# Kernel tuning notes

Hardware: AMD Instinct MI355X
Metric: run time of the kernel (lower is better)

Reference implementation:

```python
"""Hybrid causal decoder trunk, DEPTH layers over all SEQ positions.

Even layers: one combined input projection whose columns feed two parallel mixers,
  A = chunked causal gMLP spatial gating (4 channel groups x 128, chunks of 128 positions)
  B = RWKV-7 time mixing (8 heads x 64, data-dependent decay, vector-valued delta-rule state)
  outputs concatenated -> one output projection.
Odd layers: C = dilated sliding-window attention (16 heads x 64, NoPE), every head uses the
  three (window, dilation) patterns (128,1), (512,4), (2048,16) with keys gathered by stride,
  the three partial attentions combined weighted by their softmax denominators.
Every layer: pre-RMSNorm mixer + residual, then pre-RMSNorm gated FFN with causal depthwise
conv (width 3) between up-projection and activation + residual. Final RMSNorm.
Input x: (BATCH, SEQ, D_MODEL) float32. Output: (BATCH, SEQ, D_MODEL).
"""
import jax, jax.numpy as jnp
from jax import lax
import numpy as np

D_MODEL = 1024
BATCH = 1
SEQ = 16384
DEPTH = 2

N_EVEN = (DEPTH + 1) // 2
N_ODD = DEPTH // 2

A_WIDTH = D_MODEL // 2
A_GROUP = 128
A_GROUPS = A_WIDTH // A_GROUP
A_CHUNK = 128
LN_EPS = 1e-5
B_WIDTH = D_MODEL // 2
B_HEAD = 64
B_HEADS = B_WIDTH // B_HEAD
LORA_W = 64
LORA_A = 64
LORA_G = 128
GN_EPS = 64e-5
SHIFT_W = 3 * B_WIDTH + LORA_W + LORA_A + LORA_G
EVEN_IN = 2 * A_WIDTH + SHIFT_W
C_HEAD = 64
C_HEADS = D_MODEL // C_HEAD
C_PATTERNS = ((128, 1), (512, 4), (2048, 16))
Q_BLOCK = 128
NEG_INF = -1e30
D_FF = 2816
CONV_WIDTH = 3
RMS_EPS = 1e-6


def rmsnorm(x, g):
    xf = x.astype(jnp.float32)
    y = xf * lax.rsqrt(jnp.mean(xf * xf, axis=-1, keepdims=True) + RMS_EPS)
    return (y * g.astype(jnp.float32)).astype(x.dtype)


def shift_prev(h):
    return jnp.pad(h, ((0, 0), (1, 0), (0, 0)))[:, :-1]


def chunked_spatial_gating(u, v, ln_g, ln_b, w_s, b_s):
    bsz, t_len, _ = v.shape
    vf = v.astype(jnp.float32)
    mean = jnp.mean(vf, axis=-1, keepdims=True)
    var = jnp.mean(jnp.square(vf - mean), axis=-1, keepdims=True)
    vn = (vf - mean) * lax.rsqrt(var + LN_EPS) * ln_g.astype(jnp.float32) + ln_b.astype(jnp.float32)
    vc = vn.reshape(bsz, t_len // A_CHUNK, A_CHUNK, A_GROUPS, A_GROUP)
    causal = jnp.tril(jnp.ones((A_CHUNK, A_CHUNK), jnp.float32))
    mixed = jnp.einsum('gts,bnsgc->bntgc', w_s.astype(jnp.float32) * causal, vc)
    mixed = mixed + b_s.astype(jnp.float32).T[None, None, :, :, None]
    return u * mixed.reshape(bsz, t_len, A_WIDTH).astype(u.dtype)


def rwkv7_time_mix(p, mu, w0, w2, a0, a2, g2, k_k, k_a, r_k, gn_g, gn_b):
    bsz, t_len, _ = p.shape
    p = p + (shift_prev(p) - p) * mu
    cuts = np.cumsum([B_WIDTH, B_WIDTH, B_WIDTH, LORA_W, LORA_A])
    r, k, v, lw, la, lg = jnp.split(p, [int(c) for c in cuts], axis=-1)
    w = -jax.nn.softplus(-(w0 + jnp.tanh(lw) @ w2)) - 0.5
    decay = jnp.exp(-jnp.exp(w.astype(jnp.float32)))
    a = jax.nn.sigmoid(a0 + la @ a2)
    g = jax.nn.sigmoid(lg) @ g2

    def heads(z):
        return z.reshape(bsz, t_len, B_HEADS, B_HEAD).astype(jnp.float32)

    kk = heads(k * k_k)
    kk = kk * lax.rsqrt(jnp.maximum(jnp.sum(kk * kk, -1, keepdims=True), 1e-24))
    k = k * (1.0 + (a - 1.0) * k_a)
    rh, kh, vh, ah, wh = heads(r), heads(k), heads(v), heads(a), decay.reshape(bsz, t_len, B_HEADS, B_HEAD)

    def step(S, inp):
        r_t, w_t, k_t, v_t, kk_t, a_t = inp
        sa = jnp.einsum('bhvk,bhk->bhv', S, -kk_t)
        S = (S * w_t[:, :, None, :] + sa[..., None] * (kk_t * a_t)[:, :, None, :]
             + v_t[..., None] * k_t[:, :, None, :])
        return S, jnp.einsum('bhvk,bhk->bhv', S, r_t)

    tm = lambda z: jnp.swapaxes(z, 0, 1)
    S0 = jnp.zeros((bsz, B_HEADS, B_HEAD, B_HEAD), jnp.float32)
    _, o = lax.scan(step, S0, (tm(rh), tm(wh), tm(kh), tm(vh), tm(kk), tm(ah)))
    o = tm(o)
    mean = jnp.mean(o, -1, keepdims=True)
    var = jnp.mean(jnp.square(o - mean), -1, keepdims=True)
    o = ((o - mean) * lax.rsqrt(var + GN_EPS) * gn_g.reshape(B_HEADS, B_HEAD).astype(jnp.float32)
         + gn_b.reshape(B_HEADS, B_HEAD).astype(jnp.float32))
    bonus = jnp.sum(rh * kh * r_k.astype(jnp.float32), -1, keepdims=True) * vh
    out = (o + bonus).reshape(bsz, t_len, B_WIDTH).astype(p.dtype)
    return out * g


def dilated_attention(q, k, v):
    bsz, t_len = q.shape[:2]
    qf = q.astype(jnp.float32) * (C_HEAD ** -0.5)
    kf = k.astype(jnp.float32)
    vf = v.astype(jnp.float32)

    def block(t0):
        qb = lax.dynamic_slice_in_dim(qf, t0, Q_BLOCK, axis=1)
        i = t0 + jnp.arange(Q_BLOCK)
        outs, lses = [], []
        for window, dil in C_PATTERNS:
            j = jnp.arange(window // dil + 1)
            pos = i[:, None] - dil * j[None, :]
            valid = pos >= 0
            idx = jnp.maximum(pos, 0)
            kg = jnp.take(kf, idx, axis=1)
            vg = jnp.take(vf, idx, axis=1)
            s = jnp.einsum('bihd,bijhd->bhij', qb, kg)
            s = jnp.where(valid[None, None], s, NEG_INF)
            lse = jax.nn.logsumexp(s, axis=-1)
            pr = jnp.exp(s - lse[..., None])
            outs.append(jnp.einsum('bhij,bijhd->bihd', pr, vg))
            lses.append(lse)
        wts = jax.nn.softmax(jnp.stack(lses), axis=0)
        wts = jnp.transpose(wts, (0, 1, 3, 2))[..., None]
        return jnp.sum(wts * jnp.stack(outs), axis=0)

    starts = jnp.arange(t_len // Q_BLOCK) * Q_BLOCK
    ob = lax.map(block, starts)
    out = jnp.swapaxes(ob, 0, 1).reshape(bsz, t_len, C_HEADS * C_HEAD)
    return out.astype(q.dtype)


def conv_glu_ffn(h, w_up, conv_w, conv_b, w_down):
    z = h @ w_up
    z1 = shift_prev(z)
    z2 = shift_prev(z1)
    z = conv_w[0] * z2 + conv_w[1] * z1 + conv_w[2] * z + conv_b
    gate, val = jnp.split(z, 2, axis=-1)
    return (jax.nn.silu(gate) * val) @ w_down


def setup_inputs(seed: int = 0) -> dict:
    key = jax.random.key(seed)
    cnt = [0]

    def nk():
        cnt[0] += 1
        return jax.random.fold_in(key, cnt[0])

    def nrm(shape, scale):
        return scale * jax.random.normal(nk(), shape, jnp.float32)

    def gain(shape):
        return 1.0 + 0.02 * jax.random.normal(nk(), shape, jnp.float32)

    def unif(shape, lo, hi):
        return jax.random.uniform(nk(), shape, jnp.float32, lo, hi)

    D, E, O = D_MODEL, N_EVEN, N_ODD
    return {
        "x": nrm((BATCH, SEQ, D), 1.0),
        "ev_norm": gain((E, D)),
        "ev_w_in": nrm((E, D, EVEN_IN), D ** -0.5),
        "ev_ln_g": gain((E, A_WIDTH)),
        "ev_ln_b": nrm((E, A_WIDTH), 0.02),
        "ev_w_s": nrm((E, A_GROUPS, A_CHUNK, A_CHUNK), A_CHUNK ** -0.5),
        "ev_b_s": gain((E, A_GROUPS, A_CHUNK)),
        "ev_mu": unif((E, SHIFT_W), 0.0, 1.0),
        "ev_w0": unif((E, B_WIDTH), -6.5, -1.5),
        "ev_w2": nrm((E, LORA_W, B_WIDTH), 0.5 * LORA_W ** -0.5),
        "ev_a0": nrm((E, B_WIDTH), 0.1),
        "ev_a2": nrm((E, LORA_A, B_WIDTH), 0.5 * LORA_A ** -0.5),
        "ev_g2": nrm((E, LORA_G, B_WIDTH), LORA_G ** -0.5),
        "ev_k_k": 0.85 + nrm((E, B_WIDTH), 0.02),
        "ev_k_a": gain((E, B_WIDTH)),
        "ev_r_k": nrm((E, B_HEADS, B_HEAD), 0.1),
        "ev_gn_g": gain((E, B_WIDTH)),
        "ev_gn_b": nrm((E, B_WIDTH), 0.02),
        "ev_w_out": nrm((E, D, D), D ** -0.5),
        "od_norm": gain((O, D)),
        "od_w_qkv": nrm((O, D, 3 * D), D ** -0.5),
        "od_w_out": nrm((O, D, D), D ** -0.5),
        "ff_norm": gain((DEPTH, D)),
        "ff_w_up": nrm((DEPTH, D, 2 * D_FF), D ** -0.5),
        "ff_conv_w": nrm((DEPTH, CONV_WIDTH, 2 * D_FF), CONV_WIDTH ** -0.5),
        "ff_conv_b": nrm((DEPTH, 2 * D_FF), 0.02),
        "ff_w_down": nrm((DEPTH, D_FF, D), D_FF ** -0.5),
        "final_norm": gain((D,)),
    }


def reference(x, ev_norm, ev_w_in, ev_ln_g, ev_ln_b, ev_w_s, ev_b_s, ev_mu, ev_w0, ev_w2,
              ev_a0, ev_a2, ev_g2, ev_k_k, ev_k_a, ev_r_k, ev_gn_g, ev_gn_b, ev_w_out,
              od_norm, od_w_qkv, od_w_out, ff_norm, ff_w_up, ff_conv_w, ff_conv_b, ff_w_down,
              final_norm):
    bsz, t_len, _ = x.shape
    for layer in range(DEPTH):
        j = layer // 2
        if layer % 2 == 0:
            h = rmsnorm(x, ev_norm[j])
            p = h @ ev_w_in[j]
            y_a = chunked_spatial_gating(p[..., :A_WIDTH], p[..., A_WIDTH:2 * A_WIDTH],
                                         ev_ln_g[j], ev_ln_b[j], ev_w_s[j], ev_b_s[j])
            y_b = rwkv7_time_mix(p[..., 2 * A_WIDTH:], ev_mu[j], ev_w0[j], ev_w2[j], ev_a0[j],
                                 ev_a2[j], ev_g2[j], ev_k_k[j], ev_k_a[j], ev_r_k[j],
                                 ev_gn_g[j], ev_gn_b[j])
            x = x + jnp.concatenate([y_a, y_b], axis=-1) @ ev_w_out[j]
        else:
            h = rmsnorm(x, od_norm[j])
            qkv = (h @ od_w_qkv[j]).reshape(bsz, t_len, 3, C_HEADS, C_HEAD)
            y = dilated_attention(qkv[:, :, 0], qkv[:, :, 1], qkv[:, :, 2])
            x = x + y @ od_w_out[j]
        x = x + conv_glu_ffn(rmsnorm(x, ff_norm[layer]), ff_w_up[layer], ff_conv_w[layer],
                             ff_conv_b[layer], ff_w_down[layer])
    return rmsnorm(x, final_norm)
```

## Files before the change

### kernel.hip

```cpp
#include <hip/hip_runtime.h>
#include <hip/hip_cooperative_groups.h>
#include <cstdio>
#include <cstdint>
namespace cg = cooperative_groups;
namespace pg8 {
#define PG8_LAS __attribute__((address_space(3)))
typedef unsigned short bf16_t;
typedef short bf16x8 __attribute__((ext_vector_type(8)));
typedef float f32x4 __attribute__((ext_vector_type(4)));
typedef unsigned u32x4 __attribute__((ext_vector_type(4)));
constexpr int BM = 256, BK = 64, HALF = 128, HTB = HALF * BK * 2  , STAGE_BYTES = 8 * HTB, NXCD = 8, WGM = 8;

__host__ __device__ __forceinline__ int lds_byte(int r, int c) { const int st = (r >> 4) * 2 + (c >> 5), rr = r & 15, cc = c & 31, ob = rr * 64 + cc * 2; return st * 1024 + (ob ^ (((ob >> 9) & 1) << 5)); }
__host__ __device__ __forceinline__ void stage_rc(int b, int& R, int& C) { const int st = b / 1024, sb = b % 1024, swz = sb ^ (((sb >> 9) & 1) << 5); R = (st >> 1) * 16 + swz / 64; C = (st & 1) * 32 + (swz % 64) / 2; }
__host__ __device__ __forceinline__ int perm32(int rho) { const int n = rho >> 4, i = rho & 15; return 8 * (i >> 2) + 4 * n + (i & 3); }

struct Unit { int pm, pn; };
struct Gemm { const bf16_t* A; const bf16_t* Bt; int M, N, K; long tA, hA, tB, hB; int remapA; };

struct StaticOrder {
    int nM, nN, nwg, G, c;
    __host__ __device__ void init(int M, int N, int G_, int c_) { nM = M / BM; nN = N / BM; nwg = nM * nN; G = G_; c = c_; }
    __host__ __device__ void init2(int nM_, int nN_, int G_, int c_) { nM = nM_; nN = nN_; nwg = nM * nN; G = G_; c = c_; }
    __host__ __device__ bool next(int i, Unit& u) const {
        const long L = (long)i * G + c; if (L >= nwg) return false;
        int wgid = (int)L; { const int q = nwg / NXCD, r = nwg % NXCD, xcd = wgid % NXCD, off = wgid / NXCD; wgid = (xcd < r ? xcd * (q + 1) : r * (q + 1) + (xcd - r) * q) + off; }
        const int nig = WGM * nN, gid = wgid / nig, fm = gid * WGM, gsz = (nM - fm) < WGM ? (nM - fm) : WGM;
        u.pm = fm + ((wgid % nig) % gsz); u.pn = (wgid % nig) / gsz; return true;
    }
    __device__ __forceinline__ void a_ready(const Unit&) const {}
    __device__ __forceinline__ void done(const Unit&) const {}
};

__device__ __forceinline__ unsigned cvt_pk_bf16(float lo, float hi) { unsigned r; asm volatile("v_cvt_pk_bf16_f32 %0, %1, %2" : "=v"(r) : "v"(lo), "v"(hi)); return r; }
typedef float f32x2 __attribute__((ext_vector_type(2)));
__device__ __forceinline__ f32x2 gelu_pk(f32x2 v) {
    const f32x2 av = __builtin_elementwise_abs(v), d = av * 0.2316418882f + 1.0f;
    f32x2 t; t.x = __builtin_amdgcn_rcpf(d.x); t.y = __builtin_amdgcn_rcpf(d.y);
    f32x2 q = t * 0.5307027145f + (-0.7265760135f); q = q * t + 0.7107068705f; q = q * t + (-0.142248368f); q = q * t + 0.127414796f; q = q * t;
    const f32x2 s = (v * v) * (-0.72134752044f);
    f32x2 e; e.x = __builtin_amdgcn_exp2f(s.x); e.y = __builtin_amdgcn_exp2f(s.y);
    const f32x2 m = v * (q * e), r = v - m;
    f32x2 o; o.x = v.x < 0.f ? m.x : r.x; o.y = v.y < 0.f ? m.y : r.y; return o;
}

template <int ACT  > struct EpiBf16 {
    static constexpr bool PERM = true, AFTER_DRAIN = false; static_assert(ACT == 0 || ACT == 1, "EpiBf16: ACT is 0 (none) or 1 (gelu_pk)");
    bf16_t* O; int ldc; const float* bias; int split_cols; size_t split_stride; float scale0;
    __device__ __forceinline__ void operator()(const f32x4 (&acc)[2][2][4][2], const Unit& u, int wr, int wc, int fr, int fq) const {
        const int row0 = u.pm * BM + wr * 64 + fr; int colt = u.pn * BM; bf16_t* base = O;
        float sc = 1.f; if (split_cols) { const int t = colt / split_cols; base += (size_t)t * split_stride; colt -= t * split_cols; if (t == 0) sc = scale0; }
        const int col0 = colt + wc * 32 + 8 * fq, bcol0 = u.pn * BM + wc * 32 + 8 * fq;
        f32x4 bv[2][2];
#pragma unroll
        for (int bj = 0; bj < 2; ++bj)
#pragma unroll
            for (int n = 0; n < 2; ++n) bv[bj][n] = bias ? *(const f32x4*)(bias + bcol0 + bj * HALF + 4 * n) : (f32x4){0.f, 0.f, 0.f, 0.f};
#pragma unroll
        for (int ai = 0; ai < 2; ++ai)
#pragma unroll
            for (int m = 0; m < 4; ++m) { bf16_t* rowp = base + (size_t)(row0 + ai * HALF + m * 16) * ldc + col0;
#pragma unroll
                for (int bj = 0; bj < 2; ++bj) { f32x4 v0 = acc[ai][bj][m][0] + bv[bj][0], v1 = acc[ai][bj][m][1] + bv[bj][1];
                    if (ACT == 1) { f32x2 a = gelu_pk((f32x2){v0[0], v0[1]}), b = gelu_pk((f32x2){v0[2], v0[3]}), c = gelu_pk((f32x2){v1[0], v1[1]}), d = gelu_pk((f32x2){v1[2], v1[3]});
                        v0 = (f32x4){a.x, a.y, b.x, b.y}; v1 = (f32x4){c.x, c.y, d.x, d.y}; }
                    v0 = v0 * sc; v1 = v1 * sc; u32x4 w; w.x = cvt_pk_bf16(v0[0], v0[1]); w.y = cvt_pk_bf16(v0[2], v0[3]); w.z = cvt_pk_bf16(v1[0], v1[1]); w.w = cvt_pk_bf16(v1[2], v1[3]);
                    *(u32x4*)(rowp + bj * HALF) = w; } }
    }
};

template <class Epi, class Sched, bool ALIGN_EPI = false, bool SP2 = false>
__device__ __forceinline__ void gemm_phase(PG8_LAS unsigned char* lds, const Gemm g, const Sched& S, const Epi& E) {
    const int tid = threadIdx.x, wid = __builtin_amdgcn_readfirstlane(tid >> 6), lane = tid & 63, wr = wid >> 2, wc = wid & 3, fr = lane & 15, fq = lane >> 4;
    const int K = g.K, nt = K / BK;
    unsigned voffA[2], voffB[2];
#pragma unroll
    for (int i = 0; i < 2; ++i) { int R, C; stage_rc(tid * 16 + i * 8192, R, C); const int Rb = Epi::PERM ? ((R & ~31) + perm32(R & 31)) : R;
        const int Ra = g.remapA ? (R - (R >= 64 ? 2 : 0)) : R; voffA[i] = (unsigned)(Ra * K + C) * 2u; voffB[i] = (unsigned)(Rb * K + C) * 2u; }
    const size_t kstep = (size_t)(BK * 2);
    const size_t hA = (size_t)g.hA, hB = (size_t)g.hB, tA = (size_t)g.tA, tB = (size_t)g.tB;
    const unsigned ldsw = (unsigned)wid * 1024u;
    const int aoff = lds_byte(wr * 64 + fr, fq * 8), boff = lds_byte(wc * 32 + fr, fq * 8);
#define PG8_SA(b, h) (((b) * 2 + (h)) * HTB)
#define PG8_SB(b, h) ((4 + (b) * 2 + (h)) * HTB)
#define PG8_STAGE(bufoff, gbase, voff) do { _Pragma("unroll") for (int _i = 0; _i < 2; ++_i) \
        __builtin_amdgcn_global_load_lds((const unsigned*)((const char*)(gbase) + (voff)[_i]), (PG8_LAS unsigned*)(lds + (bufoff) + ldsw + _i * 8192), 16, 0, 0); } while (0)
#define PG8_LDA(dst, b, h) do { _Pragma("unroll") for (int m = 0; m < 4; ++m) _Pragma("unroll") for (int k = 0; k < 2; ++k) dst[m][k] = *(const PG8_LAS bf16x8*)(lds + PG8_SA(b, h) + aoff + m * 2048 + k * 1024); } while (0)
#define PG8_LDB(dst, b, h) do { _Pragma("unroll") for (int n = 0; n < 2; ++n) _Pragma("unroll") for (int k = 0; k < 2; ++k) dst[n][k] = *(const PG8_LAS bf16x8*)(lds + PG8_SB(b, h) + boff + n * 2048 + k * 1024); } while (0)
#define PG8_MMA(ai, bj, At, Bt) do { __builtin_amdgcn_s_setprio(1); _Pragma("unroll") for (int m = 0; m < 4; ++m) _Pragma("unroll") for (int n = 0; n < 2; ++n) _Pragma("unroll") for (int k = 0; k < 2; ++k) \
        acc[ai][bj][m][n] = __builtin_amdgcn_mfma_f32_16x16x32_bf16(Bt[n][k], At[m][k], acc[ai][bj][m][n], 0, 0, 0); __builtin_amdgcn_s_setprio(0); } while (0)
#define PG8_WAIT_V(n) asm volatile("s_waitcnt vmcnt(" #n ")" ::: "memory")
#define PG8_WAIT_L(n) asm volatile("s_waitcnt lgkmcnt(" #n ")" ::: "memory")
#define PG8_BAR __builtin_amdgcn_s_barrier()
#define PG8_SCHED __builtin_amdgcn_sched_barrier(0)
    Unit cur, nxt; int ui = 0;
    if (!S.next(0, cur)) return;
    f32x4 acc[2][2][4][2];
#pragma unroll
    for (int a = 0; a < 2; ++a)
#pragma unroll
        for (int b = 0; b < 2; ++b)
#pragma unroll
            for (int m = 0; m < 4; ++m)
#pragma unroll
                for (int n = 0; n < 2; ++n) acc[a][b][m][n] = (f32x4){0.f, 0.f, 0.f, 0.f};
    bf16x8 At[4][2], B0[2][2], B1[2][2];
    const char* cA = (const char*)g.A + (size_t)cur.pm * tA; const char* cB = (const char*)g.Bt + (size_t)cur.pn * tB;
    S.a_ready(cur);
    if constexpr (SP2) {
        PG8_STAGE(PG8_SB(0, 0), cB, voffB); PG8_STAGE(PG8_SB(0, 1), cB + hB, voffB); PG8_STAGE(PG8_SA(0, 0), cA, voffA); PG8_STAGE(PG8_SA(0, 1), cA + hA, voffA);
        if (wr == 1) PG8_BAR;
        PG8_WAIT_V(2); PG8_BAR;
        PG8_STAGE(PG8_SB(1, 0), cB + kstep, voffB); PG8_STAGE(PG8_SA(1, 0), cA + kstep, voffA); PG8_STAGE(PG8_SB(1, 1), cB + hB + kstep, voffB);
        PG8_WAIT_V(6); PG8_BAR;
    } else {
        PG8_STAGE(PG8_SB(0, 0), cB, voffB); PG8_STAGE(PG8_SA(0, 0), cA, voffA); PG8_STAGE(PG8_SB(0, 1), cB + hB, voffB); PG8_STAGE(PG8_SA(0, 1), cA + hA, voffA);
        if (wr == 1) PG8_BAR;
        PG8_WAIT_V(4); PG8_BAR;
        PG8_STAGE(PG8_SB(1, 0), cB + kstep, voffB); PG8_STAGE(PG8_SA(1, 0), cA + kstep, voffA); PG8_STAGE(PG8_SB(1, 1), cB + hB + kstep, voffB);
        PG8_WAIT_V(6); PG8_BAR;
    }
    for (;;) {
        const bool has_next = S.next(ui + 1, nxt);
        const char* nA = has_next ? (const char*)g.A + (size_t)nxt.pm * tA : cA; const char* nB = has_next ? (const char*)g.Bt + (size_t)nxt.pn * tB : cB;
        for (int t = 0; t < nt; t += 2) {
            const bool last = (t == nt - 2);
            const char* a1 = cA + (size_t)(t + 1) * kstep;
            const char* a2 = last ? nA : cA + (size_t)(t + 2) * kstep; const char* b2 = last ? nB : cB + (size_t)(t + 2) * kstep;
            const char* a3 = a2 + kstep; const char* b3 = b2 + kstep;
            if (last && has_next) S.a_ready(nxt);
            if constexpr (SP2) {
            PG8_LDB(B0, 0, 0); PG8_LDB(B1, 0, 1); PG8_SCHED; PG8_LDA(At, 0, 0); PG8_STAGE(PG8_SA(1, 1), a1 + hA, voffA);
            PG8_WAIT_V(8); PG8_WAIT_L(0); PG8_BAR; PG8_MMA(0, 0, At, B0); PG8_MMA(0, 1, At, B1); PG8_BAR; PG8_SCHED;
            PG8_LDA(At, 0, 1); PG8_STAGE(PG8_SB(0, 0), b2, voffB); PG8_STAGE(PG8_SB(0, 1), b2 + hB, voffB); PG8_STAGE(PG8_SA(0, 0), a2, voffA);
            PG8_WAIT_V(8); PG8_WAIT_L(0); PG8_BAR; PG8_MMA(1, 0, At, B0); PG8_MMA(1, 1, At, B1); PG8_BAR; PG8_SCHED;
            PG8_LDB(B0, 1, 0); PG8_LDB(B1, 1, 1); PG8_SCHED; PG8_LDA(At, 1, 0); PG8_STAGE(PG8_SA(0, 1), a2 + hA, voffA);
            PG8_WAIT_V(8); PG8_WAIT_L(0); PG8_BAR; PG8_MMA(0, 0, At, B0); PG8_MMA(0, 1, At, B1); PG8_BAR; PG8_SCHED;
            PG8_LDA(At, 1, 1); PG8_STAGE(PG8_SB(1, 0), b3, voffB); PG8_STAGE(PG8_SB(1, 1), b3 + hB, voffB); PG8_STAGE(PG8_SA(1, 0), a3, voffA);
            PG8_WAIT_V(8); PG8_WAIT_L(0); PG8_BAR; PG8_MMA(1, 0, At, B0); PG8_MMA(1, 1, At, B1); PG8_BAR; PG8_SCHED;
            } else {
            PG8_LDB(B0, 0, 0); PG8_SCHED; PG8_LDA(At, 0, 0); PG8_STAGE(PG8_SA(1, 1), a1 + hA, voffA);
            PG8_WAIT_L(8); PG8_BAR; PG8_WAIT_L(0); PG8_MMA(0, 0, At, B0); PG8_BAR; PG8_SCHED;
            PG8_LDB(B1, 0, 1); PG8_STAGE(PG8_SB(0, 0), b2, voffB);
            PG8_BAR; PG8_WAIT_L(0); PG8_MMA(0, 1, At, B1); PG8_BAR;
            PG8_LDA(At, 0, 1); PG8_STAGE(PG8_SA(0, 0), a2, voffA);
            PG8_BAR; PG8_WAIT_L(0); PG8_MMA(1, 0, At, B0); PG8_BAR; PG8_SCHED;
            PG8_STAGE(PG8_SB(0, 1), b2 + hB, voffB);
            PG8_WAIT_V(6); PG8_BAR; PG8_MMA(1, 1, At, B1); PG8_BAR;
            PG8_LDB(B0, 1, 0); PG8_SCHED; PG8_LDA(At, 1, 0); PG8_STAGE(PG8_SA(0, 1), a2 + hA, voffA);
            PG8_WAIT_L(8); PG8_BAR; PG8_WAIT_L(0); PG8_MMA(0, 0, At, B0); PG8_BAR; PG8_SCHED;
            PG8_LDB(B1, 1, 1); PG8_STAGE(PG8_SB(1, 0), b3, voffB);
            PG8_BAR; PG8_WAIT_L(0); PG8_MMA(0, 1, At, B1); PG8_BAR;
            PG8_LDA(At, 1, 1); PG8_STAGE(PG8_SA(1, 0), a3, voffA);
            PG8_BAR; PG8_WAIT_L(0); PG8_MMA(1, 0, At, B0); PG8_BAR; PG8_SCHED;
            PG8_STAGE(PG8_SB(1, 1), b3 + hB, voffB);
            PG8_WAIT_V(6); PG8_BAR; PG8_MMA(1, 1, At, B1); PG8_BAR;
            }
        }
        if constexpr (ALIGN_EPI) { if (wr == 0) PG8_BAR; }
        if constexpr (!Epi::AFTER_DRAIN) { E(acc, cur, wr, wc, fr, fq); S.done(cur); }
        if (!has_next) break;
#pragma unroll
        for (int a = 0; a < 2; ++a)
#pragma unroll
            for (int b = 0; b < 2; ++b)
#pragma unroll
                for (int m = 0; m < 4; ++m)
#pragma unroll
                    for (int n = 0; n < 2; ++n) acc[a][b][m][n] = (f32x4){0.f, 0.f, 0.f, 0.f};
        cur = nxt; cA = nA; cB = nB; ++ui;
        if constexpr (ALIGN_EPI) { if (wr == 1) PG8_BAR; }
    }
    PG8_WAIT_V(0);
    if constexpr (!ALIGN_EPI) { if (wr == 0) PG8_BAR; }
    PG8_BAR;
    if constexpr (Epi::AFTER_DRAIN) { E.fused(acc, cur, wr, wc, fr, fq, lds, wid, lane); S.done(cur); }
#undef PG8_SA
#undef PG8_SB
#undef PG8_STAGE
#undef PG8_LDA
#undef PG8_LDB
#undef PG8_MMA
#undef PG8_WAIT_V
#undef PG8_WAIT_L
#undef PG8_BAR
#undef PG8_SCHED
}
}
namespace pg8 {
template <int N> __device__ __forceinline__ float row_ror(float v) {
    const int iv = __builtin_bit_cast(int, v);
    const int a = __builtin_amdgcn_update_dpp(0, iv, 0x110 + N, 0xf, 0xf, true);
    const int b = __builtin_amdgcn_update_dpp(0, iv, 0x100 + (16 - N), 0xf, 0xf, true);
    return __builtin_bit_cast(float, a | b);
}
}
namespace pg8 {
struct EpiRes {
    static constexpr bool PERM = false, AFTER_DRAIN = false;
    const float* base; float* out; int ldc;
    __device__ __forceinline__ void operator()(const f32x4 (&acc)[2][2][4][2], const Unit& u, int wr, int wc, int fr, int fq) const {
        const int col0 = u.pn * BM + wc * 32 + 4 * fq;
#pragma unroll
        for (int ai = 0; ai < 2; ++ai)
#pragma unroll
            for (int m = 0; m < 4; ++m) { const size_t off = (size_t)(u.pm * BM + ai * HALF + wr * 64 + m * 16 + fr) * ldc + col0;
#pragma unroll
                for (int bj = 0; bj < 2; ++bj)
#pragma unroll
                    for (int n = 0; n < 2; ++n) { const f32x4 b = *(const f32x4*)(base + off + bj * HALF + n * 16); *(f32x4*)(out + off + bj * HALF + n * 16) = b + acc[ai][bj][m][n]; } }
    }
};
struct EpiConvGlu {
    static constexpr bool PERM = false, AFTER_DRAIN = false;
    bf16_t* O; const float* cw; const float* cb; int M;
    __device__ __forceinline__ void operator()(const f32x4 (&acc)[2][2][4][2], const Unit& u, int wr, int wc, int fr, int fq) const {
        const int lane = fq * 16 + fr;
        const int src1 = fq * 16 + ((fr + 15) & 15), src2 = fq * 16 + ((fr + 14) & 15);
#pragma unroll
        for (int ai = 0; ai < 2; ++ai) {
            const int pb = 248 * u.pm + 62 * (2 * ai + wr) - 2;
#pragma unroll
            for (int n = 0; n < 2; ++n) {
                const int jg = 128 * u.pn + 32 * wc + 16 * n + 4 * fq;
                const f32x4 g0 = *(const f32x4*)(cw + jg), g1 = *(const f32x4*)(cw + 5632 + jg), g2 = *(const f32x4*)(cw + 2 * 5632 + jg), gb = *(const f32x4*)(cb + jg);
                const f32x4 v0 = *(const f32x4*)(cw + 2816 + jg), v1 = *(const f32x4*)(cw + 5632 + 2816 + jg), v2 = *(const f32x4*)(cw + 2 * 5632 + 2816 + jg), vb = *(const f32x4*)(cb + 2816 + jg);
                f32x4 pg1, pg2, pv1, pv2;
#pragma unroll
                for (int m = 0; m < 4; ++m) {
                    f32x4 zg = acc[ai][0][m][n], zv = acc[ai][1][m][n];
                    const int pos = pb + 16 * m + fr;
                    if (pos < 0) { zg = (f32x4){0.f, 0.f, 0.f, 0.f}; zv = zg; }
                    f32x4 rg1, rg2, rv1, rv2;
#pragma unroll
                    for (int e = 0; e < 4; ++e) { rg1[e] = row_ror<1>(zg[e]); rg2[e] = row_ror<2>(zg[e]); rv1[e] = row_ror<1>(zv[e]); rv2[e] = row_ror<2>(zv[e]); }
                    f32x4 zg1, zg2, zv1, zv2;
                    if (m == 0) { zg1 = rg1; zg2 = rg2; zv1 = rv1; zv2 = rv2; }
                    else {
#pragma unroll
                        for (int e = 0; e < 4; ++e) { zg1[e] = fr >= 1 ? rg1[e] : pg1[e]; zg2[e] = fr >= 2 ? rg2[e] : pg2[e]; zv1[e] = fr >= 1 ? rv1[e] : pv1[e]; zv2[e] = fr >= 2 ? rv2[e] : pv2[e]; }
                    }
                    pg1 = rg1; pg2 = rg2; pv1 = rv1; pv2 = rv2;
                    const f32x4 cg = g0 * zg2 + g1 * zg1 + g2 * zg + gb;
                    const f32x4 cv = v0 * zv2 + v1 * zv1 + v2 * zv + vb;
                    f32x4 a;
#pragma unroll
                    for (int e = 0; e < 4; ++e) a[e] = cg[e] / (1.0f + __expf(-cg[e])) * cv[e];
                    if ((16 * m + fr) >= 2 && pos < M) {
                        typedef unsigned u32x2 __attribute__((ext_vector_type(2)));
                        u32x2 w; w.x = cvt_pk_bf16(a[0], a[1]); w.y = cvt_pk_bf16(a[2], a[3]);
                        *(u32x2*)(O + (size_t)pos * 2816 + jg) = w;
                    }
                }
            }
        }
        (void)lane;
    }
};
}
#define LAS __attribute__((address_space(3)))
typedef unsigned short bf16;
typedef float f32x4 __attribute__((ext_vector_type(4)));
typedef short bf16x8 __attribute__((ext_vector_type(8)));
typedef unsigned v4u __attribute__((ext_vector_type(4)));
typedef unsigned v2u __attribute__((ext_vector_type(2)));
constexpr int NWAVES = 8;
constexpr int M = 16384, D = 1024, EIN = 2816, FF = 2816, FF2 = 5632, NQKV = 3072, BW = 512;
constexpr size_t MiB = 1u << 20;
constexpr size_t WS_W2T = 1 * MiB, WS_A2T = WS_W2T + 65536, WS_G2T = WS_A2T + 65536, WS_BS = WS_G2T + 131072;
constexpr size_t WS_WA = 2 * MiB, WS_WB = 13 * MiB, WS_XN = 20 * MiB, WS_GEN = 52 * MiB, WS_END = 256 * MiB;
constexpr size_t WS_P = WS_GEN, WS_LD = WS_GEN + 88 * MiB, WS_KK = WS_LD + 32 * MiB, WS_BB = WS_KK + 16 * MiB, WS_KP = WS_BB + 16 * MiB, WS_RR = WS_KP + 16 * MiB, WS_VV = WS_RR + 16 * MiB;
static_assert(WS_VV + 16 * MiB <= WS_END, "ws map");
constexpr size_t WS_QKV = WS_GEN, WS_VT1 = WS_GEN + 96 * MiB, WS_VT4 = WS_VT1 + 32 * MiB, WS_VT16 = WS_VT4 + 32 * MiB;
static_assert(WS_VT16 + 33 * MiB <= WS_END, "ws map");
constexpr int LDS_BYTES = 147456;

__device__ __forceinline__ float bf2f(unsigned short v) { return __uint_as_float(((unsigned)v) << 16); }
typedef float f32x2_t __attribute__((ext_vector_type(2))); typedef __bf16 bf16x2_t __attribute__((ext_vector_type(2)));
__device__ __forceinline__ unsigned pk2(float lo, float hi) { f32x2_t v = {lo, hi}; bf16x2_t b = __builtin_convertvector(v, bf16x2_t); return __builtin_bit_cast(unsigned, b); }
__device__ __forceinline__ unsigned f2bf(float f) { return pk2(f, f) & 0xffffu; }
__device__ __forceinline__ float wave_sum(float v) {
#pragma unroll
    for (int o = 1; o < 64; o <<= 1) v += __shfl_xor(v, o);
    return v;
}
__device__ __forceinline__ float dpp_row_shr(float v, int n) {
    const int iv = __builtin_bit_cast(int, v); int r;
    switch (n) { case 1: r = __builtin_amdgcn_update_dpp(0, iv, 0x111, 0xf, 0xf, true); break; case 2: r = __builtin_amdgcn_update_dpp(0, iv, 0x112, 0xf, 0xf, true); break;
                 case 4: r = __builtin_amdgcn_update_dpp(0, iv, 0x114, 0xf, 0xf, true); break; default: r = __builtin_amdgcn_update_dpp(0, iv, 0x118, 0xf, 0xf, true); break; }
    return __builtin_bit_cast(float, r);
}
__device__ __forceinline__ float wave_sum_uniform(float v) {
    v += dpp_row_shr(v, 1); v += dpp_row_shr(v, 2); v += dpp_row_shr(v, 4); v += dpp_row_shr(v, 8);
    v += __builtin_bit_cast(float, __builtin_amdgcn_update_dpp(0, __builtin_bit_cast(int, v), 0x142, 0xa, 0xf, false));
    v += __builtin_bit_cast(float, __builtin_amdgcn_update_dpp(0, __builtin_bit_cast(int, v), 0x143, 0xc, 0xf, false));
    return __builtin_bit_cast(float, __builtin_amdgcn_readlane(__builtin_bit_cast(int, v), 63));
}
#define MFMA16(a, b, c) __builtin_amdgcn_mfma_f32_16x16x32_bf16((a), (b), (c), 0, 0, 0)

__device__ __forceinline__ void transpose_item(const float* W, int K, int N, bf16* WT, LAS float* scr, int item, int lane) {
    const int nblk = N / 32, kb = item / nblk, nb = item % nblk, k0 = 64 * kb, n0 = 32 * nb;
#pragma unroll 8
    for (int i = 0; i < 32; ++i) { const int kk = 2 * i + (lane >> 5); scr[kk * 33 + (lane & 31)] = W[(size_t)(k0 + kk) * N + n0 + (lane & 31)]; }
    asm volatile("s_waitcnt lgkmcnt(0)" ::: "memory");
    const int c = lane & 7;
#pragma unroll
    for (int j = 0; j < 4; ++j) { const int n = (lane >> 3) + 8 * j; const LAS float* s = scr + (8 * c) * 33 + n;
        v4u o; o.x = pk2(s[0 * 33], s[1 * 33]); o.y = pk2(s[2 * 33], s[3 * 33]); o.z = pk2(s[4 * 33], s[5 * 33]); o.w = pk2(s[6 * 33], s[7 * 33]);
        *(v4u*)(WT + (size_t)(n0 + n) * K + k0 + 8 * c) = o; }
    asm volatile("s_waitcnt lgkmcnt(0)" ::: "memory");
}
__device__ __forceinline__ void rms_row_to_bf16(const float* xrow, const float* gain, bf16* orow, int lane) {
    const f32x4* xr = (const f32x4*)xrow + lane; const f32x4* gr = (const f32x4*)gain + lane;
    f32x4 v[4]; float s = 0.f;
#pragma unroll
    for (int j = 0; j < 4; ++j) { v[j] = xr[64 * j]; s += (v[j].x * v[j].x + v[j].y * v[j].y) + (v[j].z * v[j].z + v[j].w * v[j].w); }
    const float rstd = 1.0f / sqrtf(wave_sum(s) * (1.f / D) + 1e-6f);
    v2u* o8 = (v2u*)orow + lane;
#pragma unroll
    for (int j = 0; j < 4; ++j) { const f32x4 g = gr[64 * j]; v2u w; w.x = pk2(v[j].x * rstd * g.x, v[j].y * rstd * g.y); w.y = pk2(v[j].z * rstd * g.z, v[j].w * rstd * g.w); o8[64 * j] = w; }
}
__device__ __forceinline__ void rms_row_inplace(float* xrow, const float* gain, int lane) {
    f32x4* xr = (f32x4*)xrow + lane; const f32x4* gr = (const f32x4*)gain + lane;
    f32x4 v[4]; float s = 0.f;
#pragma unroll
    for (int j = 0; j < 4; ++j) { v[j] = xr[64 * j]; s += (v[j].x * v[j].x + v[j].y * v[j].y) + (v[j].z * v[j].z + v[j].w * v[j].w); }
    const float rstd = 1.0f / sqrtf(wave_sum(s) * (1.f / D) + 1e-6f);
#pragma unroll
    for (int j = 0; j < 4; ++j) { const f32x4 g = gr[64 * j]; xr[64 * j] = v[j] * rstd * g; }
}
__device__ __forceinline__ void norm_phase(LAS unsigned char* lds, int gw, int NGW, int wave, int lane, const float* x, const float* gain, bf16* XN,
                                           const float* W1, int K1, int N1, bf16* W1t, const float* W2, int K2, int N2, bf16* W2t) {
    LAS float* scr = (LAS float*)(lds + wave * 16384);
    const int I1 = (K1 / 64) * (N1 / 32), I2 = (K2 / 64) * (N2 / 32);
    for (int it = gw; it < I1 + I2; it += NGW) {
        if (it < I1) transpose_item(W1, K1, N1, W1t, scr, it, lane); else transpose_item(W2, K2, N2, W2t, scr, it - I1, lane);
    }
    for (int m = gw; m < M; m += NGW) rms_row_to_bf16(x + (size_t)m * D, gain, XN + (size_t)m * D, lane);
}

__device__ __forceinline__ void gmlp_item(LAS unsigned char* lds, int item, int tid, int wave, int lane, const bf16* P, const float* ln_g, const float* ln_b,
                                          const float* w_s, const float* b_s, bf16* Y) {
    const int chunk = item >> 2, g = item & 3, t0 = chunk * 128;
    LAS bf16* Wm = (LAS bf16*)lds;
    LAS bf16* Vt = (LAS bf16*)(lds + 128 * 136 * 2);
    for (int i = 0; i < 16; ++i) {
        const int s = wave * 16 + i;
        const v4u raw = *(const v4u*)(P + (size_t)(t0 + s) * EIN + 512 + lane * 8);
        float v[8];
        v[0] = __uint_as_float(raw.x << 16); v[1] = __uint_as_float(raw.x & 0xffff0000u); v[2] = __uint_as_float(raw.y << 16); v[3] = __uint_as_float(raw.y & 0xffff0000u);
        v[4] = __uint_as_float(raw.z << 16); v[5] = __uint_as_float(raw.z & 0xffff0000u); v[6] = __uint_as_float(raw.w << 16); v[7] = __uint_as_float(raw.w & 0xffff0000u);
        float sum = 0.f;
#pragma unroll
        for (int e = 0; e < 8; ++e) sum += v[e];
        const float mean = wave_sum(sum) * (1.f / 512.f);
        float q = 0.f;
#pragma unroll
        for (int e = 0; e < 8; ++e) { v[e] -= mean; q += v[e] * v[e]; }
        const float rstd = 1.0f / sqrtf(wave_sum(q) * (1.f / 512.f) + 1e-5f);
        if ((lane >> 4) == g) {
#pragma unroll
            for (int e = 0; e < 8; ++e) { const int c = (lane & 15) * 8 + e, ch = g * 128 + c; Vt[c * 136 + s] = (bf16)f2bf(v[e] * rstd * ln_g[ch] + ln_b[ch]); }
        }
    }
    for (int idx = tid; idx < 128 * 32; idx += 512) {
        const int t = idx >> 5, s4 = (idx & 31) * 4;
        const f32x4 w = *(const f32x4*)(w_s + ((size_t)g * 128 + t) * 128 + s4);
        v2u o; o.x = pk2(s4 + 0 <= t ? w.x : 0.f, s4 + 1 <= t ? w.y : 0.f); o.y = pk2(s4 + 2 <= t ? w.z : 0.f, s4 + 3 <= t ? w.w : 0.f);
        *(LAS v2u*)(Wm + t * 136 + s4) = o;
    }
    __syncthreads();
    const int r = lane & 15, q4 = lane >> 4;
    f32x4 acc[8];
#pragma unroll
    for (int ct = 0; ct < 8; ++ct) acc[ct] = (f32x4){0.f, 0.f, 0.f, 0.f};
    const int nks = (16 * wave + 15) / 32 + 1;
    for (int ks = 0; ks < nks; ++ks) {
        const bf16x8 af = *(const LAS bf16x8*)(Wm + (16 * wave + r) * 136 + ks * 32 + q4 * 8);
#pragma unroll
        for (int ct = 0; ct < 8; ++ct) { const bf16x8 bfr = *(const LAS bf16x8*)(Vt + (16 * ct + r) * 136 + ks * 32 + q4 * 8); acc[ct] = MFMA16(af, bfr, acc[ct]); }
    }
#pragma unroll
    for (int ct = 0; ct < 8; ++ct)
#pragma unroll
        for (int e = 0; e < 4; ++e) {
            const int t = 16 * wave + 4 * q4 + e, c = 16 * ct + r;
            const float mixed = acc[ct][e] + b_s[g * 128 + t];
            const float u = bf2f(P[(size_t)(t0 + t) * EIN + g * 128 + c]);
            Y[(size_t)(t0 + t) * D + g * 128 + c] = (bf16)f2bf(u * mixed);
        }
    __syncthreads();
}

struct RwkvW { const float *mu, *w0, *a0, *k_k, *k_a, *r_k; const bf16 *w2t, *a2t, *g2t; };
__device__ __forceinline__ float shifted(const bf16* P, int t, int col, float mu) {
    const float cur = bf2f(P[(size_t)t * EIN + col]); const float prev = t > 0 ? bf2f(P[(size_t)(t - 1) * EIN + col]) : 0.f; return cur + (prev - cur) * mu;
}
__device__ __forceinline__ void rwkv_prep_item(LAS unsigned char* lds, int item, int tid, int wave, int lane, const bf16* P, const RwkvW& W,
                                               float* LD, bf16* KK, bf16* BB, bf16* KP, bf16* RR, bf16* VV, bf16* GG, float* BS) {
    const int t0 = item * 64;
    LAS bf16* Xl = (LAS bf16*)lds;
    for (int idx = tid; idx < 64 * 256; idx += 512) {
        const int t = idx >> 8, j = idx & 255;
        const float ps = shifted(P, t0 + t, 1024 + 1536 + j, W.mu[1536 + j]);
        const float val = j < 64 ? tanhf(ps) : (j < 128 ? ps : 1.0f / (1.0f + __expf(-ps)));
        Xl[t * 264 + j] = (bf16)f2bf(val);
    }
    __syncthreads();
    const int h = wave, r = lane & 15, q4 = lane >> 4;
    for (int tt = 0; tt < 4; ++tt) {
        f32x4 aW[4], aA[4], aG[4];
#pragma unroll
        for (int ct = 0; ct < 4; ++ct) { aW[ct] = (f32x4){0.f, 0.f, 0.f, 0.f}; aA[ct] = aW[ct]; aG[ct] = aW[ct]; }
#pragma unroll
        for (int ks = 0; ks < 2; ++ks) {
            const bf16x8 xw = *(const LAS bf16x8*)(Xl + (16 * tt + r) * 264 + ks * 32 + q4 * 8);
            const bf16x8 xa = *(const LAS bf16x8*)(Xl + (16 * tt + r) * 264 + 64 + ks * 32 + q4 * 8);
#pragma unroll
            for (int ct = 0; ct < 4; ++ct) {
                const bf16x8 yw = *(const bf16x8*)(W.w2t + (size_t)(h * 64 + 16 * ct + r) * 64 + ks * 32 + q4 * 8);
                const bf16x8 ya = *(const bf16x8*)(W.a2t + (size_t)(h * 64 + 16 * ct + r) * 64 + ks * 32 + q4 * 8);
                aW[ct] = MFMA16(xw, yw, aW[ct]); aA[ct] = MFMA16(xa, ya, aA[ct]);
            }
        }
#pragma unroll
        for (int ks = 0; ks < 4; ++ks) {
            const bf16x8 xg = *(const LAS bf16x8*)(Xl + (16 * tt + r) * 264 + 128 + ks * 32 + q4 * 8);
#pragma unroll
            for (int ct = 0; ct < 4; ++ct) {
                const bf16x8 yg = *(const bf16x8*)(W.g2t + (size_t)(h * 64 + 16 * ct + r) * 128 + ks * 32 + q4 * 8);
                aG[ct] = MFMA16(xg, yg, aG[ct]);
            }
        }
#pragma unroll
        for (int e = 0; e < 4; ++e) {
            const int t = t0 + 16 * tt + 4 * q4 + e;
            float kkr[4], av[4]; float ss = 0.f, bon = 0.f;
#pragma unroll
            for (int ct = 0; ct < 4; ++ct) {
                const int c = h * 64 + 16 * ct + r;
                const float r_ = shifted(P, t, 1024 + c, W.mu[c]);
                const float k_ = shifted(P, t, 1024 + 512 + c, W.mu[512 + c]);
                const float v_ = shifted(P, t, 1024 + 1024 + c, W.mu[1024 + c]);
                const float xw = -(W.w0[c] + aW[ct][e]);
                const float sp = xw > 20.f ? xw : log1pf(__expf(xw));
                const float wv = -sp - 0.5f;
                const float ld = -__expf(wv);
                const float a = 1.0f / (1.0f + __expf(-(W.a0[c] + aA[ct][e])));
                const float kr = k_ * W.k_k[c];
                const float kp = k_ * (1.0f + (a - 1.0f) * W.k_a[c]);
                kkr[ct] = kr; av[ct] = a; ss += kr * kr; bon += r_ * kp * W.r_k[c];
                const size_t o = (size_t)t * BW + c;
                LD[o] = ld; KP[o] = (bf16)f2bf(kp); RR[o] = (bf16)f2bf(r_); VV[o] = (bf16)f2bf(v_); GG[o] = (bf16)f2bf(aG[ct][e]);
            }
#pragma unroll
            for (int o = 1; o < 16; o <<= 1) { ss += __shfl_xor(ss, o); bon += __shfl_xor(bon, o); }
            const float inv = 1.0f / sqrtf(fmaxf(ss, 1e-24f));
#pragma unroll
            for (int ct = 0; ct < 4; ++ct) {
                const int c = h * 64 + 16 * ct + r; const size_t o = (size_t)t * BW + c;
                const float kk = kkr[ct] * inv;
                KK[o] = (bf16)f2bf(kk); BB[o] = (bf16)f2bf(kk * av[ct]);
            }
            if (r == 0) BS[(size_t)t * 8 + h] = bon;
        }
    }
    __syncthreads();
}

struct ScanRegs { unsigned short kk[8], bb[8], kp[8], rr[8], vv[8]; float ld[8]; };
__device__ __forceinline__ void scan_load(ScanRegs& R, int t0, int hc, int hv, const float* LD, const bf16* KK, const bf16* BB, const bf16* KP, const bf16* RR, const bf16* VV) {
#pragma unroll
    for (int i = 0; i < 8; ++i) { const size_t o = (size_t)(t0 + i) * BW;
        R.kk[i] = KK[o + hc]; R.bb[i] = BB[o + hc]; R.kp[i] = KP[o + hc]; R.rr[i] = RR[o + hc]; R.ld[i] = LD[o + hc]; R.vv[i] = VV[o + hv]; }
}
__device__ __forceinline__ void rwkv_scan_wave(int gwv, int lane, const float* LD, const bf16* KK, const bf16* BB, const bf16* KP, const bf16* RR, const bf16* VV, float* OSC) {
    const int h = gwv >> 6, v = gwv & 63, hc = h * 64 + lane, hv = h * 64 + v;
    float S = 0.f;
    ScanRegs cur, nxt;
    scan_load(cur, 0, hc, hv, LD, KK, BB, KP, RR, VV);
    for (int t0 = 0; t0 < M; t0 += 8) {
        const int tn = (t0 + 8 < M) ? t0 + 8 : t0;
        scan_load(nxt, tn, hc, hv, LD, KK, BB, KP, RR, VV);
#pragma unroll
        for (int i = 0; i < 8; ++i) {
            const float kk = bf2f(cur.kk[i]), bb = bf2f(cur.bb[i]), kp = bf2f(cur.kp[i]), rr = bf2f(cur.rr[i]), vv = bf2f(cur.vv[i]);
            const float dec = __expf(cur.ld[i]);
            const float sa = wave_sum_uniform(S * kk);
            S = S * dec - sa * bb + vv * kp;
            const float o = wave_sum_uniform(S * rr);
            if (lane == 0) OSC[(size_t)(t0 + i) * BW + hv] = o;
        }
        cur = nxt;
    }
}
__device__ __forceinline__ void rwkv_out_row(int t, int lane, const float* OSC, const float* BS, const bf16* VV, const bf16* GG, const float* gn_g, const float* gn_b, bf16* Y) {
    const int c0 = lane * 8;
    const f32x4 o0 = *(const f32x4*)(OSC + (size_t)t * BW + c0), o1 = *(const f32x4*)(OSC + (size_t)t * BW + c0 + 4);
    float v[8] = {o0.x, o0.y, o0.z, o0.w, o1.x, o1.y, o1.z, o1.w};
    float s = 0.f;
#pragma unroll
    for (int e = 0; e < 8; ++e) s += v[e];
    s += __shfl_xor(s, 1); s += __shfl_xor(s, 2); s += __shfl_xor(s, 4);
    const float mean = s * (1.f / 64.f);
    float q = 0.f;
#pragma unroll
    for (int e = 0; e < 8; ++e) { v[e] -= mean; q += v[e] * v[e]; }
    q += __shfl_xor(q, 1); q += __shfl_xor(q, 2); q += __shfl_xor(q, 4);
    const float rstd = 1.0f / sqrtf(q * (1.f / 64.f) + 64e-5f);
    const float bon = BS[(size_t)t * 8 + (lane >> 3)];
    const v4u vraw = *(const v4u*)(VV + (size_t)t * BW + c0), graw = *(const v4u*)(GG + (size_t)t * BW + c0);
    const unsigned vr[4] = {vraw.x, vraw.y, vraw.z, vraw.w}, gr[4] = {graw.x, graw.y, graw.z, graw.w};
    float outv[8];
#pragma unroll
    for (int e = 0; e < 8; ++e) {
        const float vv = (e & 1) ? __uint_as_float(vr[e >> 1] & 0xffff0000u) : __uint_as_float(vr[e >> 1] << 16);
        const float gg = (e & 1) ? __uint_as_float(gr[e >> 1] & 0xffff0000u) : __uint_as_float(gr[e >> 1] << 16);
        outv[e] = (v[e] * rstd * gn_g[c0 + e] + gn_b[c0 + e] + bon * vv) * gg;
    }
    v4u w; w.x = pk2(outv[0], outv[1]); w.y = pk2(outv[2], outv[3]); w.z = pk2(outv[4], outv[5]); w.w = pk2(outv[6], outv[7]);
    *(v4u*)(Y + (size_t)t * D + 512 + c0) = w;
}

__device__ __forceinline__ void vtrans_item(LAS unsigned char* lds, int item, int tid, const bf16* QKV, bf16* VT1, bf16* VT4, bf16* VT16) {
    const int h = item >> 6, blk = item & 63, t0 = blk * 256;
    LAS bf16* Vl = (LAS bf16*)lds;
#pragma unroll
    for (int i = 0; i < 4; ++i) { const int idx = tid + 512 * i, t = idx >> 3, ch = idx & 7;
        *(LAS v4u*)(Vl + t * 72 + ch * 8) = *(const v4u*)(QKV + (size_t)(t0 + t) * NQKV + 2048 + h * 64 + ch * 8); }
    __syncthreads();
#pragma unroll
    for (int i = 0; i < 4; ++i) {
        const int idx = tid + 512 * i, half = idx & 1, dd = (idx >> 1) & 63;
        { const int nbl = idx >> 7; unsigned short e[8];
#pragma unroll
          for (int k = 0; k < 8; ++k) e[k] = Vl[(16 * nbl + 8 * half + k) * 72 + dd];
          v4u o; o.x = e[0] | ((unsigned)e[1] << 16); o.y = e[2] | ((unsigned)e[3] << 16); o.z = e[4] | ((unsigned)e[5] << 16); o.w = e[6] | ((unsigned)e[7] << 16);
          *(v4u*)(VT1 + ((((size_t)h * 1024 + 16 * blk + nbl) * 64 + dd) * 16 + 8 * half)) = o; }
        { const int nbl = (idx >> 7) & 3, c4 = idx >> 9; unsigned short e[8];
#pragma unroll
          for (int k = 0; k < 8; ++k) e[k] = Vl[(4 * (16 * nbl + 8 * half + k) + c4) * 72 + dd];
          v4u o; o.x = e[0] | ((unsigned)e[1] << 16); o.y = e[2] | ((unsigned)e[3] << 16); o.z = e[4] | ((unsigned)e[5] << 16); o.w = e[6] | ((unsigned)e[7] << 16);
          *(v4u*)(VT4 + (((((size_t)h * 4 + c4) * 256 + 4 * blk + nbl) * 64 + dd) * 16 + 8 * half)) = o; }
        { const int c16 = idx >> 7; unsigned short e[8];
#pragma unroll
          for (int k = 0; k < 8; ++k) e[k] = Vl[(16 * (8 * half + k) + c16) * 72 + dd];
          v4u o; o.x = e[0] | ((unsigned)e[1] << 16); o.y = e[2] | ((unsigned)e[3] << 16); o.z = e[4] | ((unsigned)e[5] << 16); o.w = e[6] | ((unsigned)e[7] << 16);
          *(v4u*)(VT16 + (((((size_t)h * 16 + c16) * 64 + blk) * 64 + dd) * 16 + 8 * half)) = o; }
    }
    __syncthreads();
}

struct AttnFrags { bf16x8 ka0, ka1, kb0, kb1, vf[4]; };
template <int DIL>
__device__ __forceinline__ void attn_load(AttnFrags& f, const bf16* Kb, const bf16* VTc, int cp, int nb, int kA, int r, int q4) {
    constexpr int NB16 = M / DIL / 16;
    int posA = cp + DIL * (nb + kA), posB = posA + 4 * DIL;
    posA = posA < 0 ? 0 : (posA > M - 1 ? M - 1 : posA); posB = posB < 0 ? 0 : (posB > M - 1 ? M - 1 : posB);
    f.ka0 = *(const bf16x8*)(Kb + (size_t)posA * NQKV); f.ka1 = *(const bf16x8*)(Kb + (size_t)posA * NQKV + 32);
    f.kb0 = *(const bf16x8*)(Kb + (size_t)posB * NQKV); f.kb1 = *(const bf16x8*)(Kb + (size_t)posB * NQKV + 32);
    int bi = (nb >> 4) + (q4 >> 1); bi = bi < 0 ? 0 : (bi > NB16 - 1 ? NB16 - 1 : bi);
    const bf16* vp = VTc + ((size_t)bi * 64 + r) * 16 + 8 * (q4 & 1);
#pragma unroll
    for (int dt = 0; dt < 4; ++dt) f.vf[dt] = *(const bf16x8*)(vp + dt * 256);
}
__device__ __forceinline__ void attn_group(const AttnFrags& f, int nb, int nlo, int nhi, int q4, const bf16x8 (&qf)[2], f32x4 (&o)[4], float& lrun) {
    const float C = 0.125f * 1.4426950408889634f;
    f32x4 sA = (f32x4){0.f, 0.f, 0.f, 0.f}, sB = sA;
    sA = MFMA16(f.ka0, qf[0], sA); sA = MFMA16(f.ka1, qf[1], sA);
    sB = MFMA16(f.kb0, qf[0], sB); sB = MFMA16(f.kb1, qf[1], sB);
    float p[8]; float ps = 0.f;
    const int n0 = nb + 8 * q4;
#pragma unroll
    for (int e = 0; e < 8; ++e) {
        const int n = n0 + e;
        const float ex = __builtin_amdgcn_exp2f(fminf((e < 4 ? sA[e & 3] : sB[e & 3]) * C, 100.f));
        p[e] = (n >= nlo && n <= nhi) ? ex : 0.f; ps += p[e];
    }
    lrun += ps;
    v4u pw; pw.x = pk2(p[0], p[1]); pw.y = pk2(p[2], p[3]); pw.z = pk2(p[4], p[5]); pw.w = pk2(p[6], p[7]);
    const bf16x8 pf = __builtin_bit_cast(bf16x8, pw);
#pragma unroll
    for (int dt = 0; dt < 4; ++dt) o[dt] = MFMA16(f.vf[dt], pf, o[dt]);
}
template <int DIL, bool FIRST>
__device__ __forceinline__ void attn_tile(LAS float* OACC, LAS float* LACC, const bf16* QKV, const bf16* VT, int h, int blk, int cp, int nq0, int qloc0, int qstep, int lane) {
    constexpr int NB16 = M / DIL / 16;
    const int r = lane & 15, q4 = lane >> 4;
    const int qloc = qloc0 + qstep * r, pos = 256 * blk + qloc;
    bf16x8 qf[2];
    qf[0] = *(const bf16x8*)(QKV + (size_t)pos * NQKV + h * 64 + q4 * 8);
    qf[1] = *(const bf16x8*)(QKV + (size_t)pos * NQKV + h * 64 + 32 + q4 * 8);
    const int nq = nq0 + r, nlo = nq - 128 < 0 ? 0 : nq - 128, nhi = nq, ns = nq0 - 128;
    const int kA = 8 * (r >> 2) + (r & 3);
    const bf16* Kb = QKV + 1024 + h * 64 + q4 * 8;
    const bf16* VTc = VT + (size_t)(h * DIL + cp) * NB16 * 1024;
    f32x4 o[4];
#pragma unroll
    for (int dt = 0; dt < 4; ++dt) o[dt] = (f32x4){0.f, 0.f, 0.f, 0.f};
    float lrun = 0.f;
    AttnFrags fa, fb;
    attn_load<DIL>(fa, Kb, VTc, cp, ns, kA, r, q4);
    attn_load<DIL>(fb, Kb, VTc, cp, ns + 32, kA, r, q4);
    attn_group(fa, ns, nlo, nhi, q4, qf, o, lrun);
    attn_load<DIL>(fa, Kb, VTc, cp, ns + 64, kA, r, q4);
    attn_group(fb, ns + 32, nlo, nhi, q4, qf, o, lrun);
    attn_load<DIL>(fb, Kb, VTc, cp, ns + 96, kA, r, q4);
    attn_group(fa, ns + 64, nlo, nhi, q4, qf, o, lrun);
    attn_load<DIL>(fa, Kb, VTc, cp, ns + 128, kA, r, q4);
    attn_group(fb, ns + 96, nlo, nhi, q4, qf, o, lrun);
    attn_group(fa, ns + 128, nlo, nhi, q4, qf, o, lrun);
    lrun += __shfl_xor(lrun, 16); lrun += __shfl_xor(lrun, 32);
    LAS float* orow = OACC + qloc * 68 + 4 * q4;
#pragma unroll
    for (int dt = 0; dt < 4; ++dt) {
        if (FIRST) *(LAS f32x4*)(orow + 16 * dt) = o[dt];
        else { const f32x4 prev = *(const LAS f32x4*)(orow + 16 * dt); *(LAS f32x4*)(orow + 16 * dt) = prev + o[dt]; }
    }
    if (q4 == 0) { if (FIRST) LACC[qloc] = lrun; else LACC[qloc] += lrun; }
}
__device__ __forceinline__ void attn_item(LAS unsigned char* lds, int item, int tid, int wave, int lane, const bf16* QKV, const bf16* VT1, const bf16* VT4, const bf16* VT16, bf16* AO) {
    const int h = item >> 6, blk = item & 63;
    LAS float* OACC = (LAS float*)lds;
    LAS float* LACC = (LAS float*)(lds + 256 * 68 * 4);
#pragma unroll 1
    for (int a = 0; a < 2; ++a) { const int ti = 2 * wave + a; attn_tile<1, true>(OACC, LACC, QKV, VT1, h, blk, 0, 256 * blk + 16 * ti, 16 * ti, 1, lane); }
    __syncthreads();
#pragma unroll 1
    for (int a = 0; a < 2; ++a) { const int ti = 2 * wave + a, c4 = ti >> 2, jj = ti & 3; attn_tile<4, false>(OACC, LACC, QKV, VT4, h, blk, c4, 64 * blk + 16 * jj, c4 + 64 * jj, 4, lane); }
    __syncthreads();
#pragma unroll 1
    for (int a = 0; a < 2; ++a) { const int ti = 2 * wave + a; attn_tile<16, false>(OACC, LACC, QKV, VT16, h, blk, ti, 16 * blk, ti, 16, lane); }
    __syncthreads();
#pragma unroll
    for (int i = 0; i < 4; ++i) {
        const int idx = tid + 512 * i, q = idx >> 3, j = idx & 7;
        const float inv = 1.0f / LACC[q];
        const f32x4 a0 = *(const LAS f32x4*)(OACC + q * 68 + 8 * j), a1 = *(const LAS f32x4*)(OACC + q * 68 + 8 * j + 4);
        v4u w; w.x = pk2(a0[0] * inv, a0[1] * inv); w.y = pk2(a0[2] * inv, a0[3] * inv); w.z = pk2(a1[0] * inv, a1[1] * inv); w.w = pk2(a1[2] * inv, a1[3] * inv);
        *(v4u*)(AO + (size_t)(256 * blk + q) * D + h * 64 + 8 * j) = w;
    }
    __syncthreads();
}
constexpr int CH_CL = 0, CH_AT = 17408, CH_RT = CH_AT + 9216, CH_BT = CH_RT + 9216, CH_KT = CH_BT + 9216, CH_BHT = CH_KT + 9216, CH_KHT = CH_BHT + 9216, CH_VT = CH_KHT + 9216,
              CH_MABF = CH_VT + 9216, CH_MAK = CH_MABF + 17408, CH_MBR = CH_MAK + 9216, CH_MKR = CH_MBR + 9216, CH_GL = CH_MKR + 9216, CH_MABB = CH_GL + 256, CH_TJ = CH_MABB + 9216, CH_END = CH_TJ + 2048;
static_assert(CH_END <= 147456, "chunk LDS map");
__device__ __forceinline__ void unpack8(const v4u raw, float (&v)[8]) {
    v[0] = __uint_as_float(raw.x << 16); v[1] = __uint_as_float(raw.x & 0xffff0000u); v[2] = __uint_as_float(raw.y << 16); v[3] = __uint_as_float(raw.y & 0xffff0000u);
    v[4] = __uint_as_float(raw.z << 16); v[5] = __uint_as_float(raw.z & 0xffff0000u); v[6] = __uint_as_float(raw.w << 16); v[7] = __uint_as_float(raw.w & 0xffff0000u);
}
__device__ __forceinline__ v4u pack8(const float (&v)[8]) { v4u o; o.x = pk2(v[0], v[1]); o.y = pk2(v[2], v[3]); o.z = pk2(v[4], v[5]); o.w = pk2(v[6], v[7]); return o; }

__device__ __forceinline__ void rwkv_chunk_item(LAS unsigned char* lds, int item, int tid, int wave, int lane, const bf16* P, const RwkvW& W, bf16* VV, bf16* GG, float* BS,
                                                bf16* PMT, float* SLOC, bf16* QT, float* OLT) {
    const int c = item >> 3, h = item & 7, t0 = c * 64;
    LAS float* CL = (LAS float*)(lds + CH_CL); LAS float* Y5F = (LAS float*)(lds + CH_CL);
    LAS bf16* AT = (LAS bf16*)(lds + CH_AT); LAS bf16* RT = (LAS bf16*)(lds + CH_RT); LAS bf16* BT = (LAS bf16*)(lds + CH_BT); LAS bf16* KT = (LAS bf16*)(lds + CH_KT);
    LAS bf16* UB = BT; LAS bf16* WB = KT;
    LAS bf16* BHT = (LAS bf16*)(lds + CH_BHT); LAS bf16* KHT = (LAS bf16*)(lds + CH_KHT); LAS bf16* VT = (LAS bf16*)(lds + CH_VT);
    LAS float* MABF = (LAS float*)(lds + CH_MABF); LAS bf16* MAK = (LAS bf16*)(lds + CH_MAK); LAS bf16* MBR = (LAS bf16*)(lds + CH_MBR); LAS bf16* MKR = (LAS bf16*)(lds + CH_MKR);
    LAS float* GL = (LAS float*)(lds + CH_GL); LAS bf16* MABB = (LAS bf16*)(lds + CH_MABB); LAS bf16* TJB = (LAS bf16*)(lds + CH_TJ);
    LAS bf16* Xl = (LAS bf16*)(lds + CH_MABF);
    LAS float* LDv = (LAS float*)(lds + CH_AT);
    LAS float* SSP = (LAS float*)(lds + CH_TJ);
    const int r = lane & 15, q4 = lane >> 4, par = wave & 1;
    for (int idx = tid; idx < 64 * 256; idx += 512) {
        const int t = idx >> 8, j = idx & 255;
        const float ps = shifted(P, t0 + t, 1024 + 1536 + j, W.mu[1536 + j]);
        const float val = j < 64 ? tanhf(ps) : (j < 128 ? ps : 1.0f / (1.0f + __expf(-ps)));
        Xl[t * 264 + j] = (bf16)f2bf(val);
    }
    __syncthreads();
    const int tt = wave >> 1;
    float kr_[2][4], a_[2][4], kp_[2][4], r_s[2][4], v_s[2][4];
    {
        f32x4 aW[2], aA[2], aG[2];
#pragma unroll
        for (int ci = 0; ci < 2; ++ci) { aW[ci] = (f32x4){0.f, 0.f, 0.f, 0.f}; aA[ci] = aW[ci]; aG[ci] = aW[ci]; }
#pragma unroll
        for (int ks = 0; ks < 2; ++ks) {
            const bf16x8 xw = *(const LAS bf16x8*)(Xl + (16 * tt + r) * 264 + ks * 32 + q4 * 8);
            const bf16x8 xa = *(const LAS bf16x8*)(Xl + (16 * tt + r) * 264 + 64 + ks * 32 + q4 * 8);
#pragma unroll
            for (int ci = 0; ci < 2; ++ci) {
                const int crow = h * 64 + 16 * (2 * par + ci) + r;
                const bf16x8 yw = *(const bf16x8*)(W.w2t + (size_t)crow * 64 + ks * 32 + q4 * 8);
                const bf16x8 ya = *(const bf16x8*)(W.a2t + (size_t)crow * 64 + ks * 32 + q4 * 8);
                aW[ci] = MFMA16(xw, yw, aW[ci]); aA[ci] = MFMA16(xa, ya, aA[ci]);
            }
        }
#pragma unroll
        for (int ks = 0; ks < 4; ++ks) {
            const bf16x8 xg = *(const LAS bf16x8*)(Xl + (16 * tt + r) * 264 + 128 + ks * 32 + q4 * 8);
#pragma unroll
            for (int ci = 0; ci < 2; ++ci) {
                const bf16x8 yg = *(const bf16x8*)(W.g2t + (size_t)(h * 64 + 16 * (2 * par + ci) + r) * 128 + ks * 32 + q4 * 8);
                aG[ci] = MFMA16(xg, yg, aG[ci]);
            }
        }
#pragma unroll
        for (int e = 0; e < 4; ++e) {
            const int tl = 16 * tt + 4 * q4 + e, t = t0 + tl;
            float ss = 0.f, bon = 0.f;
#pragma unroll
            for (int ci = 0; ci < 2; ++ci) {
                const int cl_ = 16 * (2 * par + ci) + r, cc = h * 64 + cl_;
                const float rv = shifted(P, t, 1024 + cc, W.mu[cc]);
                const float kv = shifted(P, t, 1024 + 512 + cc, W.mu[512 + cc]);
                const float vv = shifted(P, t, 1024 + 1024 + cc, W.mu[1024 + cc]);
                const float xw = -(W.w0[cc] + aW[ci][e]);
                const float sp = xw > 20.f ? xw : log1pf(__expf(xw));
                const float ld = -__expf(-sp - 0.5f);
                const float a = 1.0f / (1.0f + __expf(-(W.a0[cc] + aA[ci][e])));
                const float kr = kv * W.k_k[cc];
                const float kp = kv * (1.0f + (a - 1.0f) * W.k_a[cc]);
                kr_[ci][e] = kr; a_[ci][e] = a; kp_[ci][e] = bf2f((bf16)f2bf(kp)); r_s[ci][e] = bf2f((bf16)f2bf(rv)); v_s[ci][e] = vv;
                ss += kr * kr; bon += rv * kp * W.r_k[cc];
                LDv[tl * 64 + cl_] = ld;
                const size_t o = (size_t)t * BW + cc;
                VV[o] = (bf16)f2bf(vv); GG[o] = (bf16)f2bf(aG[ci][e]);
            }
#pragma unroll
            for (int o = 1; o < 16; o <<= 1) { ss += __shfl_xor(ss, o); bon += __shfl_xor(bon, o); }
            if (r == 0) { SSP[tl * 2 + par] = ss; SSP[128 + tl * 2 + par] = bon; }
        }
    }
    __syncthreads();
    if (tid < 64) {
        float run = 0.f;
#pragma unroll 16
        for (int t = 0; t < 64; ++t) { run += LDv[t * 64 + tid]; CL[t * 64 + tid] = run; }
        GL[tid] = __expf(run);
    } else if (tid < 128) {
        const int tl = tid - 64;
        BS[(size_t)(t0 + tl) * 8 + h] = SSP[128 + tl * 2] + SSP[128 + tl * 2 + 1];
    }
    __syncthreads();
    {
#pragma unroll
        for (int ci = 0; ci < 2; ++ci) {
            const int k = 16 * (2 * par + ci) + r;
            const float clL = CL[63 * 64 + k];
            float bh[4], kh[4], vq[4];
#pragma unroll
            for (int e = 0; e < 4; ++e) {
                const int tl = 16 * tt + 4 * q4 + e;
                const float inv = 1.0f / sqrtf(fmaxf(SSP[tl * 2] + SSP[tl * 2 + 1], 1e-24f));
                const float kk = bf2f((bf16)f2bf(kr_[ci][e] * inv));
                const float bb = bf2f((bf16)f2bf(kk * a_[ci][e]));
                const float cl = CL[tl * 64 + k], clp = tl > 0 ? CL[(tl - 1) * 64 + k] : 0.f;
                const float en = __expf(-cl), eh = __expf(clL - cl);
                AT[tl * 72 + k] = (bf16)f2bf(-kk * __expf(clp)); RT[tl * 72 + k] = (bf16)f2bf(r_s[ci][e] * __expf(cl));
                BT[tl * 72 + k] = (bf16)f2bf(bb * en); KT[tl * 72 + k] = (bf16)f2bf(kp_[ci][e] * en);
                bh[e] = bb * eh; kh[e] = kp_[ci][e] * eh; vq[e] = v_s[ci][e];
            }
            const int tb = 16 * tt + 4 * q4;
            v2u w; w.x = pk2(bh[0], bh[1]); w.y = pk2(bh[2], bh[3]); *(LAS v2u*)(BHT + k * 72 + tb) = w;
            w.x = pk2(kh[0], kh[1]); w.y = pk2(kh[2], kh[3]); *(LAS v2u*)(KHT + k * 72 + tb) = w;
            w.x = pk2(vq[0], vq[1]); w.y = pk2(vq[2], vq[3]); *(LAS v2u*)(VT + k * 72 + tb) = w;
        }
    }
    __syncthreads();
    {
        const int mi = wave >> 1;
        const LAS bf16* X = (mi == 0 || mi == 2) ? BT : KT; const LAS bf16* Y = (mi < 2) ? AT : RT;
        f32x4 acc[2][4];
#pragma unroll
        for (int a = 0; a < 2; ++a)
#pragma unroll
            for (int b = 0; b < 4; ++b) acc[a][b] = (f32x4){0.f, 0.f, 0.f, 0.f};
#pragma unroll
        for (int ks = 0; ks < 2; ++ks) {
            bf16x8 xf[2], yf[4];
#pragma unroll
            for (int a = 0; a < 2; ++a) xf[a] = *(const LAS bf16x8*)(X + (16 * (2 * par + a) + r) * 72 + ks * 32 + q4 * 8);
#pragma unroll
            for (int b = 0; b < 4; ++b) yf[b] = *(const LAS bf16x8*)(Y + (16 * b + r) * 72 + ks * 32 + q4 * 8);
#pragma unroll
            for (int a = 0; a < 2; ++a)
#pragma unroll
                for (int b = 0; b < 4; ++b) acc[a][b] = MFMA16(xf[a], yf[b], acc[a][b]);
        }
#pragma unroll
        for (int a = 0; a < 2; ++a)
#pragma unroll
            for (int b = 0; b < 4; ++b) {
                const int s0 = 16 * (2 * par + a) + 4 * q4, t = 16 * b + r;
                f32x4 m;
#pragma unroll
                for (int e = 0; e < 4; ++e) m[e] = ((mi < 2) ? (s0 + e < t) : (s0 + e <= t)) ? acc[a][b][e] : 0.f;
                if (mi == 0) { *(LAS f32x4*)(MABF + t * 68 + s0) = m; v2u w; w.x = pk2(m[0], m[1]); w.y = pk2(m[2], m[3]); *(LAS v2u*)(MABB + t * 72 + s0) = w; }
                else { LAS bf16* Mo = (mi == 1) ? MAK : (mi == 2 ? MBR : MKR); v2u w; w.x = pk2(m[0], m[1]); w.y = pk2(m[2], m[3]); *(LAS v2u*)(Mo + t * 72 + s0) = w; }
            }
    }
    __syncthreads();
    {
        const int vt = wave >> 1;
        f32x4 acc[2];
        acc[0] = (f32x4){0.f, 0.f, 0.f, 0.f}; acc[1] = acc[0];
#pragma unroll
        for (int ks = 0; ks < 2; ++ks) {
            const bf16x8 xf = *(const LAS bf16x8*)(VT + (16 * vt + r) * 72 + ks * 32 + q4 * 8);
#pragma unroll
            for (int b = 0; b < 2; ++b) { const bf16x8 yf = *(const LAS bf16x8*)(MAK + (16 * (2 * par + b) + r) * 72 + ks * 32 + q4 * 8); acc[b] = MFMA16(xf, yf, acc[b]); }
        }
#pragma unroll
        for (int b = 0; b < 2; ++b)
#pragma unroll
            for (int e = 0; e < 4; ++e) Y5F[(16 * vt + 4 * q4 + e) * 68 + 16 * (2 * par + b) + r] = acc[b][e];
    }
    __syncthreads();
    if (wave == 0) {
        const int J = lane >> 4, i = lane & 15;
        float tr[16];
#pragma unroll
        for (int t = 0; t < 16; ++t) {
            float acc = (t == i) ? 1.f : 0.f;
#pragma unroll
            for (int s2 = 0; s2 < t; ++s2) acc += tr[s2] * MABF[(16 * J + t) * 68 + 16 * J + s2];
            tr[t] = acc;
        }
#pragma unroll
        for (int t = 0; t < 16; ++t) TJB[(16 * J + t) * 16 + i] = (bf16)f2bf(tr[t]);
    }
    __syncthreads();
    {
        unsigned xb[4][2];
#pragma unroll
        for (int J = 0; J < 4; ++J) {
            f32x4 z;
            if (wave < 4) z = *(const LAS f32x4*)(Y5F + (16 * wave + r) * 68 + 16 * J + 4 * q4);
            else {
#pragma unroll
                for (int e = 0; e < 4; ++e) z[e] = bf2f(AT[(16 * J + 4 * q4 + e) * 72 + 16 * (wave - 4) + r]);
            }
#pragma unroll
            for (int I = 0; I < J; I += 2) {
                const bool two = (I + 1 < J);
                const v2u m0 = *(const LAS v2u*)(MABB + (16 * J + r) * 72 + 16 * I + 4 * q4);
                v2u m1; m1.x = 0u; m1.y = 0u;
                if (two) m1 = *(const LAS v2u*)(MABB + (16 * J + r) * 72 + 16 * (I + 1) + 4 * q4);
                v4u fa; fa.x = m0.x; fa.y = m0.y; fa.z = m1.x; fa.w = m1.y;
                v4u fb; fb.x = xb[I][0]; fb.y = xb[I][1]; fb.z = two ? xb[I + 1 < 4 ? I + 1 : 3][0] : 0u; fb.w = two ? xb[I + 1 < 4 ? I + 1 : 3][1] : 0u;
                z = MFMA16(__builtin_bit_cast(bf16x8, fa), __builtin_bit_cast(bf16x8, fb), z);
            }
            const unsigned zh0 = pk2(z[0], z[1]), zh1 = pk2(z[2], z[3]);
            const unsigned zl0 = pk2(z[0] - __uint_as_float(zh0 << 16), z[1] - __uint_as_float(zh0 & 0xffff0000u)), zl1 = pk2(z[2] - __uint_as_float(zh1 << 16), z[3] - __uint_as_float(zh1 & 0xffff0000u));
            const v2u tw = *(const LAS v2u*)(TJB + (16 * J + r) * 16 + 4 * q4);
            v4u ft; ft.x = tw.x; ft.y = tw.y; ft.z = 0u; ft.w = 0u;
            v4u fh; fh.x = zh0; fh.y = zh1; fh.z = 0u; fh.w = 0u;
            v4u fl; fl.x = zl0; fl.y = zl1; fl.z = 0u; fl.w = 0u;
            f32x4 x = (f32x4){0.f, 0.f, 0.f, 0.f};
            x = MFMA16(__builtin_bit_cast(bf16x8, ft), __builtin_bit_cast(bf16x8, fh), x);
            x = MFMA16(__builtin_bit_cast(bf16x8, ft), __builtin_bit_cast(bf16x8, fl), x);
            xb[J][0] = pk2(x[0], x[1]); xb[J][1] = pk2(x[2], x[3]);
            LAS bf16* Xo = (wave < 4) ? (UB + (16 * wave + r) * 72) : (WB + (16 * (wave - 4) + r) * 72);
            v2u w; w.x = xb[J][0]; w.y = xb[J][1];
            *(LAS v2u*)(Xo + 16 * J + 4 * q4) = w;
        }
    }
    __syncthreads();
    {
        const int kind = wave >> 1;
        const LAS bf16* X1; const LAS bf16* Y1; const LAS bf16* X2 = nullptr; const LAS bf16* Y2 = nullptr;
        if (kind == 0) { X1 = UB; Y1 = MBR; X2 = VT; Y2 = MKR; }
        else if (kind == 1) { X1 = BHT; Y1 = UB; X2 = KHT; Y2 = VT; }
        else if (kind == 2) { X1 = WB; Y1 = MBR; }
        else { X1 = WB; Y1 = BHT; }
        f32x4 acc[2][4];
#pragma unroll
        for (int a = 0; a < 2; ++a)
#pragma unroll
            for (int b = 0; b < 4; ++b) acc[a][b] = (f32x4){0.f, 0.f, 0.f, 0.f};
#pragma unroll
        for (int ks = 0; ks < 2; ++ks) {
            bf16x8 xf[2], yf[4];
#pragma unroll
            for (int a = 0; a < 2; ++a) xf[a] = *(const LAS bf16x8*)(X1 + (16 * (2 * par + a) + r) * 72 + ks * 32 + q4 * 8);
#pragma unroll
            for (int b = 0; b < 4; ++b) yf[b] = *(const LAS bf16x8*)(Y1 + (16 * b + r) * 72 + ks * 32 + q4 * 8);
#pragma unroll
            for (int a = 0; a < 2; ++a)
#pragma unroll
                for (int b = 0; b < 4; ++b) acc[a][b] = MFMA16(xf[a], yf[b], acc[a][b]);
        }
        if (kind < 2) {
#pragma unroll
            for (int ks = 0; ks < 2; ++ks) {
                bf16x8 xf[2], yf[4];
#pragma unroll
                for (int a = 0; a < 2; ++a) xf[a] = *(const LAS bf16x8*)(X2 + (16 * (2 * par + a) + r) * 72 + ks * 32 + q4 * 8);
#pragma unroll
                for (int b = 0; b < 4; ++b) yf[b] = *(const LAS bf16x8*)(Y2 + (16 * b + r) * 72 + ks * 32 + q4 * 8);
#pragma unroll
                for (int a = 0; a < 2; ++a)
#pragma unroll
                    for (int b = 0; b < 4; ++b) acc[a][b] = MFMA16(xf[a], yf[b], acc[a][b]);
            }
        }
#pragma unroll
        for (int a = 0; a < 2; ++a)
#pragma unroll
            for (int b = 0; b < 4; ++b) {
                const int i0 = 16 * (2 * par + a) + 4 * q4, j = 16 * b + r;
                if (kind == 0) *(f32x4*)(OLT + ((size_t)item * 64 + j) * 64 + i0) = acc[a][b];
                else if (kind == 1) *(f32x4*)(SLOC + ((size_t)item * 64 + j) * 64 + i0) = acc[a][b];
                else if (kind == 2) {
                    const v2u rw = *(const LAS v2u*)(RT + j * 72 + i0);
                    v2u w; w.x = pk2(acc[a][b][0] + __uint_as_float(rw.x << 16), acc[a][b][1] + __uint_as_float(rw.x & 0xffff0000u));
                    w.y = pk2(acc[a][b][2] + __uint_as_float(rw.y << 16), acc[a][b][3] + __uint_as_float(rw.y & 0xffff0000u));
                    *(v2u*)(QT + ((size_t)item * 64 + j) * 64 + i0) = w;
                } else {
                    f32x4 m = acc[a][b];
#pragma unroll
                    for (int e = 0; e < 4; ++e) if (i0 + e == j) m[e] += GL[j];
                    v2u w; w.x = pk2(m[0], m[1]); w.y = pk2(m[2], m[3]);
                    *(v2u*)(PMT + ((size_t)item * 64 + j) * 64 + i0) = w;
                }
            }
    }
    __syncthreads();
}

struct ScanOps { bf16x8 pf[4][2]; f32x4 sl[4]; };
__device__ __forceinline__ void scan_ops_load(ScanOps& o, int it, int v, int r, int q4, const bf16* PMT, const float* SLOC) {
#pragma unroll
    for (int kt = 0; kt < 4; ++kt) {
        o.sl[kt] = *(const f32x4*)(SLOC + ((size_t)it * 64 + v) * 64 + 16 * kt + 4 * q4);
#pragma unroll
        for (int ks = 0; ks < 2; ++ks) {
            const bf16* p = PMT + ((size_t)it * 64 + 16 * kt + r) * 64 + 32 * ks + 4 * q4;
            const v2u lo = *(const v2u*)p, hi = *(const v2u*)(p + 16);
            v4u w; w.x = lo.x; w.y = lo.y; w.z = hi.x; w.w = hi.y;
            o.pf[kt][ks] = __builtin_bit_cast(bf16x8, w);
        }
    }
}
__device__ __forceinline__ void scan_step(const ScanOps& o, int c, int it, int v, int q4, int lane, LAS unsigned char* lds, bf16* SC) {
    volatile LAS int* flag = (volatile LAS int*)(lds + 16384);
    LAS v4u* slot_in = (LAS v4u*)(lds + (c & 1) * 8192);
    LAS v4u* slot_out = (LAS v4u*)(lds + ((c + 1) & 1) * 8192);
    while (*flag != c) __builtin_amdgcn_s_sleep(1);
    asm volatile("" ::: "memory");
    const v4u h0 = slot_in[lane], h1 = slot_in[64 + lane], l0 = slot_in[128 + lane], l1 = slot_in[192 + lane];
    { bf16* sc = SC + ((size_t)it * 64 + v) * 64 + 4 * q4;
      v2u w; w.x = h0.x; w.y = h0.y; *(v2u*)(sc) = w; w.x = h0.z; w.y = h0.w; *(v2u*)(sc + 16) = w;
      w.x = h1.x; w.y = h1.y; *(v2u*)(sc + 32) = w; w.x = h1.z; w.y = h1.w; *(v2u*)(sc + 48) = w; }
    const bf16x8 sh0 = __builtin_bit_cast(bf16x8, h0), sh1 = __builtin_bit_cast(bf16x8, h1), sl0 = __builtin_bit_cast(bf16x8, l0), sl1 = __builtin_bit_cast(bf16x8, l1);
    unsigned hw[4][2], lw[4][2];
#pragma unroll
    for (int kt = 0; kt < 4; ++kt) {
        f32x4 n = o.sl[kt];
        n = MFMA16(o.pf[kt][0], sh0, n); n = MFMA16(o.pf[kt][1], sh1, n);
        n = MFMA16(o.pf[kt][0], sl0, n); n = MFMA16(o.pf[kt][1], sl1, n);
        hw[kt][0] = pk2(n[0], n[1]); hw[kt][1] = pk2(n[2], n[3]);
        lw[kt][0] = pk2(n[0] - __uint_as_float(hw[kt][0] << 16), n[1] - __uint_as_float(hw[kt][0] & 0xffff0000u));
        lw[kt][1] = pk2(n[2] - __uint_as_float(hw[kt][1] << 16), n[3] - __uint_as_float(hw[kt][1] & 0xffff0000u));
    }
    v4u o0, o1, o2, o3;
    o0.x = hw[0][0]; o0.y = hw[0][1]; o0.z = hw[1][0]; o0.w = hw[1][1];
    o1.x = hw[2][0]; o1.y = hw[2][1]; o1.z = hw[3][0]; o1.w = hw[3][1];
    o2.x = lw[0][0]; o2.y = lw[0][1]; o2.z = lw[1][0]; o2.w = lw[1][1];
    o3.x = lw[2][0]; o3.y = lw[2][1]; o3.z = lw[3][0]; o3.w = lw[3][1];
    slot_out[lane] = o0; slot_out[64 + lane] = o1; slot_out[128 + lane] = o2; slot_out[192 + lane] = o3;
    asm volatile("s_waitcnt lgkmcnt(0)" ::: "memory");
    if (lane == 0) *flag = c + 1;
}
__device__ __forceinline__ void rwkv_state_scan_wg(LAS unsigned char* lds, int hv, int tid, int wave, int lane, const bf16* PMT, const float* SLOC, bf16* SC) {
    const int h = hv >> 2, vt = hv & 3, r = lane & 15, q4 = lane >> 4, v = 16 * vt + r;
    constexpr int NC = M / 64;
    for (int i = tid; i < 16384 / 4 + 16; i += 512) ((LAS unsigned*)lds)[i] = 0u;
    __syncthreads();
    ScanOps A, B;
    scan_ops_load(A, wave * 8 + h, v, r, q4, PMT, SLOC);
    scan_ops_load(B, (wave + 8) * 8 + h, v, r, q4, PMT, SLOC);
    for (int j = 0; j < NC / 8; j += 2) {
        const int cA = wave + 8 * j, cB = cA + 8;
        scan_step(A, cA, cA * 8 + h, v, q4, lane, lds, SC);
        if (j + 2 < NC / 8) scan_ops_load(A, (cA + 16) * 8 + h, v, r, q4, PMT, SLOC);
        scan_step(B, cB, cB * 8 + h, v, q4, lane, lds, SC);
        if (j + 3 < NC / 8) scan_ops_load(B, (cB + 16) * 8 + h, v, r, q4, PMT, SLOC);
    }
    __syncthreads();
}
__device__ __forceinline__ void rwkv_chunk_out(int item, int lane, const bf16* SC, const bf16* QT, const float* OLT, const float* BS, const bf16* VV, const bf16* GG,
                                               const float* gn_g, const float* gn_b, bf16* Y) {
    const int c = item >> 3, h = item & 7, r = lane & 15, q4 = lane >> 4;
    bf16x8 sf[4][2];
#pragma unroll
    for (int vt = 0; vt < 4; ++vt)
#pragma unroll
        for (int ks = 0; ks < 2; ++ks) sf[vt][ks] = *(const bf16x8*)(SC + ((size_t)item * 64 + 16 * vt + r) * 64 + 32 * ks + 8 * q4);
    f32x4 gg4[4], gb4[4];
#pragma unroll
    for (int vt = 0; vt < 4; ++vt) { gg4[vt] = *(const f32x4*)(gn_g + h * 64 + 16 * vt + 4 * q4); gb4[vt] = *(const f32x4*)(gn_b + h * 64 + 16 * vt + 4 * q4); }
    for (int tt = 0; tt < 4; ++tt) {
        const int tl = 16 * tt + r, t = c * 64 + tl;
        bf16x8 qf[2];
#pragma unroll
        for (int ks = 0; ks < 2; ++ks) qf[ks] = *(const bf16x8*)(QT + ((size_t)item * 64 + tl) * 64 + 32 * ks + 8 * q4);
        f32x4 o[4]; float s = 0.f;
#pragma unroll
        for (int vt = 0; vt < 4; ++vt) {
            o[vt] = *(const f32x4*)(OLT + ((size_t)item * 64 + tl) * 64 + 16 * vt + 4 * q4);
            o[vt] = MFMA16(sf[vt][0], qf[0], o[vt]); o[vt] = MFMA16(sf[vt][1], qf[1], o[vt]);
            s += (o[vt][0] + o[vt][1]) + (o[vt][2] + o[vt][3]);
        }
        s += __shfl_xor(s, 16); s += __shfl_xor(s, 32);
        const float mean = s * (1.f / 64.f);
        float qv = 0.f;
#pragma unroll
        for (int vt = 0; vt < 4; ++vt) { o[vt] = o[vt] - mean; qv += (o[vt][0] * o[vt][0] + o[vt][1] * o[vt][1]) + (o[vt][2] * o[vt][2] + o[vt][3] * o[vt][3]); }
        qv += __shfl_xor(qv, 16); qv += __shfl_xor(qv, 32);
        const float rstd = 1.0f / sqrtf(qv * (1.f / 64.f) + 64e-5f);
        const float bon = BS[(size_t)t * 8 + h];
#pragma unroll
        for (int vt = 0; vt < 4; ++vt) {
            const size_t oo = (size_t)t * BW + h * 64 + 16 * vt + 4 * q4;
            const v2u vr = *(const v2u*)(VV + oo), gr = *(const v2u*)(GG + oo);
            const float v0 = __uint_as_float(vr.x << 16), v1 = __uint_as_float(vr.x & 0xffff0000u), v2 = __uint_as_float(vr.y << 16), v3 = __uint_as_float(vr.y & 0xffff0000u);
            const float g0 = __uint_as_float(gr.x << 16), g1 = __uint_as_float(gr.x & 0xffff0000u), g2 = __uint_as_float(gr.y << 16), g3 = __uint_as_float(gr.y & 0xffff0000u);
            const f32x4 y = o[vt] * rstd * gg4[vt] + gb4[vt];
            v2u w; w.x = pk2((y[0] + bon * v0) * g0, (y[1] + bon * v1) * g1); w.y = pk2((y[2] + bon * v2) * g2, (y[3] + bon * v3) * g3);
            *(v2u*)(Y + (size_t)t * D + 512 + h * 64 + 16 * vt + 4 * q4) = w;
        }
    }
}
#define XB_TMO      128
#define XB_XCNT(j)  (256  + 64 * (j))
#define XB_XSUB(j)  (1280 + 64 * (j))
#define XB_XGEN(j)  (2304 + 64 * (j))
#define XB_TOP      3328
#define XB_TOPGEN   3392
#define XCD_BAR_WORDS 3456
#define XB_SPIN_CAP (1u << 18)

__device__ __forceinline__ unsigned xb_ld(unsigned* p)              { return __hip_atomic_load(p, __ATOMIC_RELAXED, __HIP_MEMORY_SCOPE_AGENT); }
__device__ __forceinline__ unsigned xb_add(unsigned* p, unsigned v) { return __hip_atomic_fetch_add(p, v, __ATOMIC_RELAXED, __HIP_MEMORY_SCOPE_AGENT); }
__device__ __forceinline__ unsigned xb_xcc_id() { return (unsigned)__builtin_amdgcn_s_getreg((3 << 11) | 20) & 0xFu; }
#define XB_SPIN(cond, bar) do { unsigned _sp = 0; while (cond) { __builtin_amdgcn_s_sleep(1); \
    if ((++_sp & 255u) == 0u) { if (xb_ld(&(bar)[XB_TMO])) break; if (_sp > XB_SPIN_CAP) { atomicAdd(&(bar)[XB_TMO], 1u); break; } } } } while (0)

struct XcdBarrier {
    unsigned* bar; unsigned x;
    volatile LAS unsigned* st;
};

__device__ __forceinline__ XcdBarrier xcd_barrier_post(unsigned* bar, volatile LAS unsigned* st) {
    XcdBarrier b; b.bar = bar; b.x = xb_xcc_id(); b.st = st;
    if (threadIdx.x == 0) (void)xb_add(&bar[XB_XCNT(b.x)], 1u);
    return b;
}
__device__ __forceinline__ void xcd_barrier_complete(unsigned* bar, unsigned x, unsigned& nloc, unsigned& nx) {
    const unsigned G = gridDim.x * gridDim.y * gridDim.z;
    unsigned sum, cnt, mine, sp = 0u;
    for (;;) {
        sum = 0u; cnt = 0u; mine = 0u;
#pragma unroll
        for (unsigned j = 0; j < 16; ++j) { const unsigned c = xb_ld(&bar[XB_XCNT(j)]); sum += c; cnt += (c > 0u) ? 1u : 0u; mine = (j == x) ? c : mine; }
        if (sum == G) break;
        __builtin_amdgcn_s_sleep(1);
        if ((++sp & 255u) == 0u) { if (xb_ld(&bar[XB_TMO])) break; if (sp > XB_SPIN_CAP) { atomicAdd(&bar[XB_TMO], 1u); break; } }
    }
    nloc = mine > 0u ? mine : 1u; nx = cnt > 0u ? cnt : 1u;
}

__device__ __forceinline__ void xcd_barrier(const XcdBarrier& b) {
    asm volatile("s_waitcnt vmcnt(0)" ::: "memory");
    __syncthreads();
    if (threadIdx.x == 0) {
        unsigned* bar = b.bar;
        __builtin_amdgcn_s_waitcnt(0);
        unsigned nloc = b.st[0], nx = b.st[1];
        if (nloc == 0u) { xcd_barrier_complete(bar, b.x, nloc, nx); b.st[0] = nloc; b.st[1] = nx; }
        const unsigned old = xb_add(&bar[XB_XSUB(b.x)], 1u);
        const unsigned gen = old / nloc;
        if (old + 1u == (gen + 1u) * nloc) {
            __builtin_amdgcn_fence(__ATOMIC_RELEASE, "agent");
            asm volatile("s_waitcnt vmcnt(0)" ::: "memory");
            const unsigned og = xb_add(&bar[XB_TOP], 1u);
            const unsigned tg = og / nx;
            if (og + 1u == (tg + 1u) * nx) xb_add(&bar[XB_TOPGEN], 1u);
            else XB_SPIN(xb_ld(&bar[XB_TOPGEN]) == tg, bar);
            __builtin_amdgcn_fence(__ATOMIC_ACQUIRE, "agent");
            xb_add(&bar[XB_XGEN(b.x)], 1u);
            asm volatile("s_waitcnt vmcnt(0)" ::: "memory");
        } else {
            XB_SPIN(xb_ld(&bar[XB_XGEN(b.x)]) == gen, bar);
            __builtin_amdgcn_fence(__ATOMIC_ACQUIRE, "agent");
            asm volatile("s_waitcnt vmcnt(0)" ::: "memory");
        }
    }
    __syncthreads();
}
struct Args { const float* in[28]; float* out; unsigned char* ws; };
#define GRID_SYNC() xcd_barrier(xbar)
#define PHASE_VARS int tid = threadIdx.x; asm volatile("" : "+v"(tid)); const int lane = tid & 63; const int wave = __builtin_amdgcn_readfirstlane(tid >> 6); \
    int G = gridDim.x; asm volatile("" : "+s"(G)); int bx = blockIdx.x; asm volatile("" : "+s"(bx)); const int gw = bx * NWAVES + wave, NGW = G * NWAVES; (void)lane; (void)gw; (void)NGW; (void)tid
#define WSP(T, off) ((T*)(args.ws + (off)))
#define XIN (args.in[0])
#define OUTF (args.out)
#define WA WSP(bf16, WS_WA)
#define WB WSP(bf16, WS_WB)
#define XN WSP(bf16, WS_XN)
#define P WSP(bf16, WS_P)
#define LD WSP(float, WS_LD)
#define KK WSP(bf16, WS_KK)
#define BB WSP(bf16, WS_BB)
#define KP WSP(bf16, WS_KP)
#define RR WSP(bf16, WS_RR)
#define VV WSP(bf16, WS_VV)
#define GG ((bf16*)args.out)
#define SCB ((bf16*)((unsigned char*)args.out + 16 * MiB))
#define OLT ((float*)((unsigned char*)args.out + 32 * MiB))
#define PMT WSP(bf16, WS_LD)
#define SLOC WSP(float, WS_LD + 16 * MiB)
#define QTB WSP(bf16, WS_LD + 48 * MiB)
#define BS WSP(float, WS_BS)
#define W2T WSP(bf16, WS_W2T)
#define A2T WSP(bf16, WS_A2T)
#define G2T WSP(bf16, WS_G2T)
#define YC WSP(bf16, WS_XN)
#define ACT WSP(bf16, WS_GEN)
#define QKV WSP(bf16, WS_QKV)
#define VT1 WSP(bf16, WS_VT1)
#define VT4 WSP(bf16, WS_VT4)
#define VT16 WSP(bf16, WS_VT16)
__global__ void __launch_bounds__(NWAVES * 64, 2) hybrid_fwd(Args args) {
    extern __shared__ __attribute__((aligned(16))) unsigned char lds_raw[];
    LAS unsigned char* lds = (LAS unsigned char*)lds_raw;
    if (threadIdx.x < 16) ((LAS unsigned*)(lds + LDS_BYTES - 64))[threadIdx.x] = 0u;
    __syncthreads();
    const XcdBarrier xbar = xcd_barrier_post((unsigned*)args.ws, (volatile LAS unsigned*)(lds + LDS_BYTES - 64));

    { PHASE_VARS;
    {
        LAS float* scr = (LAS float*)(lds + wave * 16384);
        const int IL = 16 + 16 + 32;
        for (int it = gw; it < IL; it += NGW) {
            if (it < 16) transpose_item(args.in[9], 64, 512, W2T, scr, it, lane);
            else if (it < 32) transpose_item(args.in[11], 64, 512, A2T, scr, it - 16, lane);
            else transpose_item(args.in[12], 128, 512, G2T, scr, it - 32, lane);
        }
        norm_phase(lds, gw, NGW, wave, lane, XIN, args.in[1], XN, args.in[2], D, EIN, WA, args.in[18], D, D, WB);
    }

    }
    cg::this_grid().sync();
    { PHASE_VARS;

    {
        pg8::Gemm g{XN, WA, M, EIN, D, 256L * D * 2, 128L * D * 2, 256L * D * 2, 128L * D * 2, 0}; pg8::StaticOrder S; S.init(M, EIN, G, bx);
        pg8::EpiBf16<0> E{P, EIN, nullptr, 0, 0, 1.f};
        pg8::gemm_phase<pg8::EpiBf16<0>, pg8::StaticOrder, true, true>(lds, g, S, E);
    }

    }
    GRID_SYNC();
    { PHASE_VARS;
        RwkvW W{args.in[7], args.in[8], args.in[10], args.in[13], args.in[14], args.in[15], W2T, A2T, G2T};
        for (int it = bx; it < (M / 64) * 8; it += G) rwkv_chunk_item(lds, it, tid, wave, lane, P, W, VV, GG, BS, PMT, SLOC, QTB, OLT);
    }
    GRID_SYNC();
    { PHASE_VARS;
        if (bx < 32) rwkv_state_scan_wg(lds, bx, tid, wave, lane, PMT, SLOC, SCB);
        else for (int it = bx - 32; it < (M / 128) * 4; it += G - 32) gmlp_item(lds, it, tid, wave, lane, P, args.in[3], args.in[4], args.in[5], args.in[6], YC);
    }
    GRID_SYNC();
    { PHASE_VARS;
        for (int it = gw; it < (M / 64) * 8; it += NGW) rwkv_chunk_out(it, lane, SCB, QTB, OLT, BS, VV, GG, args.in[16], args.in[17], YC);
    }
    GRID_SYNC();
    { PHASE_VARS;

    {
        pg8::Gemm g{YC, WB, M, D, D, 256L * D * 2, 128L * D * 2, 256L * D * 2, 128L * D * 2, 0}; pg8::StaticOrder S; S.init(M, D, G, bx);
        pg8::EpiRes E{XIN, OUTF, D};
        pg8::gemm_phase<pg8::EpiRes, pg8::StaticOrder, true, true>(lds, g, S, E);
    }

    }
    GRID_SYNC();
    { PHASE_VARS;
        norm_phase(lds, gw, NGW, wave, lane, OUTF, args.in[22] + 0 * D, XN, args.in[23] + (size_t)0 * D * FF2, D, FF2, WA, args.in[26] + (size_t)0 * FF * D, FF, D, WB);
    }
    GRID_SYNC();
    { PHASE_VARS;
        pg8::Gemm g{XN - 2 * D, WA, M, FF2, D, 248L * D * 2, 124L * D * 2, 128L * D * 2, 2816L * D * 2, 1}; pg8::StaticOrder S; S.init2(67, 22, G, bx);
        pg8::EpiConvGlu E{ACT, args.in[24] + (size_t)0 * 3 * FF2, args.in[25] + (size_t)0 * FF2, M};
        pg8::gemm_phase<pg8::EpiConvGlu, pg8::StaticOrder, true, true>(lds, g, S, E);
    }
    GRID_SYNC();
    { PHASE_VARS;
        pg8::Gemm g{ACT, WB, M, D, FF, 256L * FF * 2, 128L * FF * 2, 256L * FF * 2, 128L * FF * 2, 0}; pg8::StaticOrder S; S.init(M, D, G, bx);
        pg8::EpiRes E{OUTF, OUTF, D};
        pg8::gemm_phase<pg8::EpiRes, pg8::StaticOrder, true, true>(lds, g, S, E);
    }
    GRID_SYNC();
    { PHASE_VARS;
        norm_phase(lds, gw, NGW, wave, lane, OUTF, args.in[19], XN, args.in[20], D, NQKV, WA, args.in[21], D, D, WB);
    }
    GRID_SYNC();
    { PHASE_VARS;
        pg8::Gemm g{XN, WA, M, NQKV, D, 256L * D * 2, 128L * D * 2, 256L * D * 2, 128L * D * 2, 0}; pg8::StaticOrder S; S.init(M, NQKV, G, bx);
        pg8::EpiBf16<0> E{QKV, NQKV, nullptr, 0, 0, 1.f};
        pg8::gemm_phase<pg8::EpiBf16<0>, pg8::StaticOrder, true, true>(lds, g, S, E);
    }
    GRID_SYNC();
    { PHASE_VARS;
        for (int it = bx; it < 16 * 64; it += G) vtrans_item(lds, it, tid, QKV, VT1, VT4, VT16);
    }
    GRID_SYNC();
    { PHASE_VARS;
        for (int it = bx; it < 16 * 64; it += G) attn_item(lds, it, tid, wave, lane, QKV, VT1, VT4, VT16, YC);
    }
    GRID_SYNC();
    { PHASE_VARS;
        pg8::Gemm g{YC, WB, M, D, D, 256L * D * 2, 128L * D * 2, 256L * D * 2, 128L * D * 2, 0}; pg8::StaticOrder S; S.init(M, D, G, bx);
        pg8::EpiRes E{OUTF, OUTF, D};
        pg8::gemm_phase<pg8::EpiRes, pg8::StaticOrder, true, true>(lds, g, S, E);
    }
    GRID_SYNC();
    { PHASE_VARS;
        norm_phase(lds, gw, NGW, wave, lane, OUTF, args.in[22] + 1 * D, XN, args.in[23] + (size_t)1 * D * FF2, D, FF2, WA, args.in[26] + (size_t)1 * FF * D, FF, D, WB);
    }
    GRID_SYNC();
    { PHASE_VARS;
        pg8::Gemm g{XN - 2 * D, WA, M, FF2, D, 248L * D * 2, 124L * D * 2, 128L * D * 2, 2816L * D * 2, 1}; pg8::StaticOrder S; S.init2(67, 22, G, bx);
        pg8::EpiConvGlu E{ACT, args.in[24] + (size_t)1 * 3 * FF2, args.in[25] + (size_t)1 * FF2, M};
        pg8::gemm_phase<pg8::EpiConvGlu, pg8::StaticOrder, true, true>(lds, g, S, E);
    }
    GRID_SYNC();
    { PHASE_VARS;
        pg8::Gemm g{ACT, WB, M, D, FF, 256L * FF * 2, 128L * FF * 2, 256L * FF * 2, 128L * FF * 2, 0}; pg8::StaticOrder S; S.init(M, D, G, bx);
        pg8::EpiRes E{OUTF, OUTF, D};
        pg8::gemm_phase<pg8::EpiRes, pg8::StaticOrder, true, true>(lds, g, S, E);
    }
    GRID_SYNC();
    { PHASE_VARS;
        for (int m = gw; m < M; m += NGW) rms_row_inplace(OUTF + (size_t)m * D, args.in[27], lane);
    }
}

#undef WSP
#undef XIN
#undef OUTF
#undef WA
#undef WB
#undef XN
#undef P
#undef LD
#undef KK
#undef BB
#undef KP
#undef RR
#undef VV
#undef GG
#undef SCB
#undef OLT
#undef PMT
#undef SLOC
#undef QTB
#undef BS
#undef W2T
#undef A2T
#undef G2T
#undef YC
#undef ACT
#undef QKV
#undef VT1
#undef VT4
#undef VT16
extern "C" void kernel_launch(void* const* d_in, const int* in_sizes, int n_in, void* d_out, int out_size, void* d_ws, size_t ws_size, hipStream_t stream) {
    static int grid = 0;
    if (grid == 0) {
        if (n_in != 28 || in_sizes[0] != M * D || out_size != M * D || ws_size < WS_END) { fprintf(stderr, "kernel_launch: unexpected shapes (n_in %d, in0 %d, out %d, ws %zu)\n", n_in, n_in > 0 ? in_sizes[0] : -1, out_size, ws_size); grid = -1; return; }
        int dev = 0, cus = 0, per_cu = 0;
        if (hipGetDevice(&dev) != hipSuccess || hipDeviceGetAttribute(&cus, hipDeviceAttributeMultiprocessorCount, dev) != hipSuccess) { grid = -1; return; }
        if (hipFuncSetAttribute((const void*)hybrid_fwd, hipFuncAttributeMaxDynamicSharedMemorySize, LDS_BYTES) != hipSuccess) { fprintf(stderr, "kernel_launch: hipFuncSetAttribute failed\n"); grid = -1; return; }
        if (hipOccupancyMaxActiveBlocksPerMultiprocessor(&per_cu, (const void*)hybrid_fwd, NWAVES * 64, LDS_BYTES) != hipSuccess || per_cu < 1) { fprintf(stderr, "kernel_launch: occupancy query says %d\n", per_cu); per_cu = 1; }
        (void)hipGetLastError();
        grid = cus;
    }
    if (grid < 0) return;
    if (hipMemsetAsync(d_ws, 0, 65536, stream) != hipSuccess) { fprintf(stderr, "kernel_launch: hipMemsetAsync failed\n"); return; }
    Args a{};
    for (int i = 0; i < 28; ++i) a.in[i] = (const float*)d_in[i];
    a.out = (float*)d_out; a.ws = (unsigned char*)d_ws;
    void* kargs[] = {&a};
    hipError_t e = hipLaunchCooperativeKernel((const void*)hybrid_fwd, dim3(grid), dim3(NWAVES * 64), kargs, LDS_BYTES, stream);
    if (e != hipSuccess) fprintf(stderr, "kernel_launch: cooperative launch failed: %s (grid %d)\n", hipGetErrorString(e), grid);
}
```

Before: 1.818 ms.

## Restructure RWKV chunk and state scan, batch loads in norms and gMLP

Several changes land together. The RWKV chunk phase now processes all 8 heads of a chunk per block, with the shifted LoRA inputs computed once into a global scratch buffer instead of per-head LDS recomputation. The state scan moves from ping-pong between waves to a single consumer wave fed through an 8-slot LDS ring by producer waves. Also included: paired-row RMSNorm, hoisted loads in gMLP and transpose, a single-DPP row rotate, a cheaper softplus/tanh, and recomputing the barrier struct at each sync. The aim is to cut redundant recomputation and serialization latency, at the cost of extra global traffic through scratch and spin-wait risks.

New measurement: 1.722 ms. -5.3%, faster.

```diff
diff --git a/kernel.hip b/kernel.hip
--- a/kernel.hip
+++ b/kernel.hip
@@ -71,7 +71,8 @@
 
 template <class Epi, class Sched, bool ALIGN_EPI = false, bool SP2 = false>
 __device__ __forceinline__ void gemm_phase(PG8_LAS unsigned char* lds, const Gemm g, const Sched& S, const Epi& E) {
-    const int tid = threadIdx.x, wid = __builtin_amdgcn_readfirstlane(tid >> 6), lane = tid & 63, wr = wid >> 2, wc = wid & 3, fr = lane & 15, fq = lane >> 4;
+    int tid_ = threadIdx.x; asm volatile("" : "+v"(tid_));
+    const int tid = tid_, wid = __builtin_amdgcn_readfirstlane(tid >> 6), lane = tid & 63, wr = wid >> 2, wc = wid & 3, fr = lane & 15, fq = lane >> 4;
     const int K = g.K, nt = K / BK;
     unsigned voffA[2], voffB[2];
 #pragma unroll
@@ -189,10 +190,7 @@
 }
 namespace pg8 {
 template <int N> __device__ __forceinline__ float row_ror(float v) {
-    const int iv = __builtin_bit_cast(int, v);
-    const int a = __builtin_amdgcn_update_dpp(0, iv, 0x110 + N, 0xf, 0xf, true);
-    const int b = __builtin_amdgcn_update_dpp(0, iv, 0x100 + (16 - N), 0xf, 0xf, true);
-    return __builtin_bit_cast(float, a | b);
+    return __builtin_bit_cast(float, __builtin_amdgcn_update_dpp(0, __builtin_bit_cast(int, v), 0x120 + N, 0xf, 0xf, false));
 }
 }
 namespace pg8 {
@@ -300,8 +298,11 @@
 
 __device__ __forceinline__ void transpose_item(const float* W, int K, int N, bf16* WT, LAS float* scr, int item, int lane) {
     const int nblk = N / 32, kb = item / nblk, nb = item % nblk, k0 = 64 * kb, n0 = 32 * nb;
-#pragma unroll 8
-    for (int i = 0; i < 32; ++i) { const int kk = 2 * i + (lane >> 5); scr[kk * 33 + (lane & 31)] = W[(size_t)(k0 + kk) * N + n0 + (lane & 31)]; }
+    float wv[32];
+#pragma unroll
+    for (int i = 0; i < 32; ++i) wv[i] = W[(size_t)(k0 + 2 * i + (lane >> 5)) * N + n0 + (lane & 31)];
+#pragma unroll
+    for (int i = 0; i < 32; ++i) scr[(2 * i + (lane >> 5)) * 33 + (lane & 31)] = wv[i];
     asm volatile("s_waitcnt lgkmcnt(0)" ::: "memory");
     const int c = lane & 7;
 #pragma unroll
@@ -319,6 +320,22 @@
     v2u* o8 = (v2u*)orow + lane;
 #pragma unroll
     for (int j = 0; j < 4; ++j) { const f32x4 g = gr[64 * j]; v2u w; w.x = pk2(v[j].x * rstd * g.x, v[j].y * rstd * g.y); w.y = pk2(v[j].z * rstd * g.z, v[j].w * rstd * g.w); o8[64 * j] = w; }
+}
+__device__ __forceinline__ void rms_row2_to_bf16(const float* xa, const float* xb, const float* gain, bf16* oa, bf16* ob, int lane) {
+    const f32x4* ra = (const f32x4*)xa + lane; const f32x4* rb = (const f32x4*)xb + lane; const f32x4* gr = (const f32x4*)gain + lane;
+    f32x4 va[4], vb[4]; float sa = 0.f, sb = 0.f;
+#pragma unroll
+    for (int j = 0; j < 4; ++j) { va[j] = ra[64 * j]; vb[j] = rb[64 * j]; }
+#pragma unroll
+    for (int j = 0; j < 4; ++j) { sa += (va[j].x * va[j].x + va[j].y * va[j].y) + (va[j].z * va[j].z + va[j].w * va[j].w); sb += (vb[j].x * vb[j].x + vb[j].y * vb[j].y) + (vb[j].z * vb[j].z + vb[j].w * vb[j].w); }
+#pragma unroll
+    for (int o = 1; o < 64; o <<= 1) { sa += __shfl_xor(sa, o); sb += __shfl_xor(sb, o); }
+    const float ka = 1.0f / sqrtf(sa * (1.f / D) + 1e-6f), kb = 1.0f / sqrtf(sb * (1.f / D) + 1e-6f);
+    v2u* pa = (v2u*)oa + lane; v2u* pb = (v2u*)ob + lane;
+#pragma unroll
+    for (int j = 0; j < 4; ++j) { const f32x4 g = gr[64 * j];
+        v2u w; w.x = pk2(va[j].x * ka * g.x, va[j].y * ka * g.y); w.y = pk2(va[j].z * ka * g.z, va[j].w * ka * g.w); pa[64 * j] = w;
+        v2u u; u.x = pk2(vb[j].x * kb * g.x, vb[j].y * kb * g.y); u.y = pk2(vb[j].z * kb * g.z, vb[j].w * kb * g.w); pb[64 * j] = u; }
 }
 __device__ __forceinline__ void rms_row_inplace(float* xrow, const float* gain, int lane) {
     f32x4* xr = (f32x4*)xrow + lane; const f32x4* gr = (const f32x4*)gain + lane;
@@ -336,7 +353,7 @@
     for (int it = gw; it < I1 + I2; it += NGW) {
         if (it < I1) transpose_item(W1, K1, N1, W1t, scr, it, lane); else transpose_item(W2, K2, N2, W2t, scr, it - I1, lane);
     }
-    for (int m = gw; m < M; m += NGW) rms_row_to_bf16(x + (size_t)m * D, gain, XN + (size_t)m * D, lane);
+    for (int m = gw; m < M; m += 2 * NGW) rms_row2_to_bf16(x + (size_t)m * D, x + (size_t)(m + NGW) * D, gain, XN + (size_t)m * D, XN + (size_t)(m + NGW) * D, lane);
 }
 
 __device__ __forceinline__ void gmlp_item(LAS unsigned char* lds, int item, int tid, int wave, int lane, const bf16* P, const float* ln_g, const float* ln_b,
@@ -344,9 +361,16 @@
     const int chunk = item >> 2, g = item & 3, t0 = chunk * 128;
     LAS bf16* Wm = (LAS bf16*)lds;
     LAS bf16* Vt = (LAS bf16*)(lds + 128 * 136 * 2);
+    v4u raws[16];
+#pragma unroll
+    for (int i = 0; i < 16; ++i) raws[i] = *(const v4u*)(P + (size_t)(t0 + wave * 16 + i) * EIN + 512 + lane * 8);
+    float lg8[8], lb8[8];
+#pragma unroll
+    for (int e = 0; e < 8; ++e) { const int ch = g * 128 + (lane & 15) * 8 + e; lg8[e] = ln_g[ch]; lb8[e] = ln_b[ch]; }
+#pragma unroll
     for (int i = 0; i < 16; ++i) {
         const int s = wave * 16 + i;
-        const v4u raw = *(const v4u*)(P + (size_t)(t0 + s) * EIN + 512 + lane * 8);
+        const v4u raw = raws[i];
         float v[8];
         v[0] = __uint_as_float(raw.x << 16); v[1] = __uint_as_float(raw.x & 0xffff0000u); v[2] = __uint_as_float(raw.y << 16); v[3] = __uint_as_float(raw.y & 0xffff0000u);
         v[4] = __uint_as_float(raw.z << 16); v[5] = __uint_as_float(raw.z & 0xffff0000u); v[6] = __uint_as_float(raw.w << 16); v[7] = __uint_as_float(raw.w & 0xffff0000u);
@@ -360,7 +384,7 @@
         const float rstd = 1.0f / sqrtf(wave_sum(q) * (1.f / 512.f) + 1e-5f);
         if ((lane >> 4) == g) {
 #pragma unroll
-            for (int e = 0; e < 8; ++e) { const int c = (lane & 15) * 8 + e, ch = g * 128 + c; Vt[c * 136 + s] = (bf16)f2bf(v[e] * rstd * ln_g[ch] + ln_b[ch]); }
+            for (int e = 0; e < 8; ++e) { const int c = (lane & 15) * 8 + e; Vt[c * 136 + s] = (bf16)f2bf(v[e] * rstd * lg8[e] + lb8[e]); }
         }
     }
     for (int idx = tid; idx < 128 * 32; idx += 512) {
@@ -651,36 +675,60 @@
 }
 __device__ __forceinline__ v4u pack8(const float (&v)[8]) { v4u o; o.x = pk2(v[0], v[1]); o.y = pk2(v[2], v[3]); o.z = pk2(v[4], v[5]); o.w = pk2(v[6], v[7]); return o; }
 
-__device__ __forceinline__ void rwkv_chunk_item(LAS unsigned char* lds, int item, int tid, int wave, int lane, const bf16* P, const RwkvW& W, bf16* VV, bf16* GG, float* BS,
-                                                bf16* PMT, float* SLOC, bf16* QT, float* OLT) {
-    const int c = item >> 3, h = item & 7, t0 = c * 64;
+__device__ __forceinline__ void rwkv_chunk_block(LAS unsigned char* lds, int c, int tid, int wave, int lane, const bf16* P, const RwkvW& W, bf16* VV, bf16* GG, float* BS,
+                                                 bf16* PMT, float* SLOC, bf16* QT, float* OLT, bf16* XLG) {
+    const int t0 = c * 64;
+    bf16* Xg = XLG + (size_t)c * 64 * 256;
     LAS float* CL = (LAS float*)(lds + CH_CL); LAS float* Y5F = (LAS float*)(lds + CH_CL);
     LAS bf16* AT = (LAS bf16*)(lds + CH_AT); LAS bf16* RT = (LAS bf16*)(lds + CH_RT); LAS bf16* BT = (LAS bf16*)(lds + CH_BT); LAS bf16* KT = (LAS bf16*)(lds + CH_KT);
     LAS bf16* UB = BT; LAS bf16* WB = KT;
     LAS bf16* BHT = (LAS bf16*)(lds + CH_BHT); LAS bf16* KHT = (LAS bf16*)(lds + CH_KHT); LAS bf16* VT = (LAS bf16*)(lds + CH_VT);
     LAS float* MABF = (LAS float*)(lds + CH_MABF); LAS bf16* MAK = (LAS bf16*)(lds + CH_MAK); LAS bf16* MBR = (LAS bf16*)(lds + CH_MBR); LAS bf16* MKR = (LAS bf16*)(lds + CH_MKR);
     LAS float* GL = (LAS float*)(lds + CH_GL); LAS bf16* MABB = (LAS bf16*)(lds + CH_MABB); LAS bf16* TJB = (LAS bf16*)(lds + CH_TJ);
-    LAS bf16* Xl = (LAS bf16*)(lds + CH_MABF);
     LAS float* LDv = (LAS float*)(lds + CH_AT);
     LAS float* SSP = (LAS float*)(lds + CH_TJ);
     const int r = lane & 15, q4 = lane >> 4, par = wave & 1;
-    for (int idx = tid; idx < 64 * 256; idx += 512) {
-        const int t = idx >> 8, j = idx & 255;
-        const float ps = shifted(P, t0 + t, 1024 + 1536 + j, W.mu[1536 + j]);
-        const float val = j < 64 ? tanhf(ps) : (j < 128 ? ps : 1.0f / (1.0f + __expf(-ps)));
-        Xl[t * 264 + j] = (bf16)f2bf(val);
-    }
+    {
+        v4u cur[4], prv[4];
+#pragma unroll
+        for (int i = 0; i < 4; ++i) {
+            const int idx = tid + 512 * i, t = idx >> 5, j8 = (idx & 31) * 8;
+            const bf16* p = P + (size_t)(t0 + t) * EIN + 1024 + 1536 + j8;
+            cur[i] = *(const v4u*)p;
+            if (t0 + t > 0) prv[i] = *(const v4u*)(p - EIN); else { prv[i].x = 0u; prv[i].y = 0u; prv[i].z = 0u; prv[i].w = 0u; }
+        }
+#pragma unroll
+        for (int i = 0; i < 4; ++i) {
+            const int idx = tid + 512 * i, t = idx >> 5, j8 = (idx & 31) * 8;
+            float cv[8], pv[8], ov[8];
+            unpack8(cur[i], cv); unpack8(prv[i], pv);
+            const f32x4 m0 = *(const f32x4*)(W.mu + 1536 + j8), m1 = *(const f32x4*)(W.mu + 1536 + j8 + 4);
+            const float mu8[8] = {m0.x, m0.y, m0.z, m0.w, m1.x, m1.y, m1.z, m1.w};
+#pragma unroll
+            for (int e = 0; e < 8; ++e) {
+                const float ps = cv[e] + (pv[e] - cv[e]) * mu8[e];
+                ov[e] = j8 < 64 ? (1.0f - 2.0f / (1.0f + __expf(2.0f * ps))) : (j8 < 128 ? ps : 1.0f / (1.0f + __expf(-ps)));
+            }
+            *(v4u*)(Xg + t * 256 + j8) = pack8(ov);
+        }
+    }
+    __threadfence();
     __syncthreads();
     const int tt = wave >> 1;
-    float kr_[2][4], a_[2][4], kp_[2][4], r_s[2][4], v_s[2][4];
+#pragma unroll 1
+    for (int h = 0; h < 8; ++h) {
+    const int item = c * 8 + h;
+    int tid_o = tid; asm volatile("" : "+v"(tid_o));
+    const int tid = tid_o, lane = tid & 63, wave = __builtin_amdgcn_readfirstlane(tid >> 6), r = lane & 15, q4 = lane >> 4, par = wave & 1, tt = wave >> 1;
+    (void)lane;
+    float kr_[2][4]; unsigned apk[2][2], kpk[2][2], rpk[2][2], vpk[2][2];
     {
         f32x4 aW[2], aA[2], aG[2];
 #pragma unroll
         for (int ci = 0; ci < 2; ++ci) { aW[ci] = (f32x4){0.f, 0.f, 0.f, 0.f}; aA[ci] = aW[ci]; aG[ci] = aW[ci]; }
 #pragma unroll
         for (int ks = 0; ks < 2; ++ks) {
-            const bf16x8 xw = *(const LAS bf16x8*)(Xl + (16 * tt + r) * 264 + ks * 32 + q4 * 8);
-            const bf16x8 xa = *(const LAS bf16x8*)(Xl + (16 * tt + r) * 264 + 64 + ks * 32 + q4 * 8);
+            const bf16x8 xw = *(const bf16x8*)(Xg + (16 * tt + r) * 256 + ks * 32 + q4 * 8), xa = *(const bf16x8*)(Xg + (16 * tt + r) * 256 + 64 + ks * 32 + q4 * 8);
 #pragma unroll
             for (int ci = 0; ci < 2; ++ci) {
                 const int crow = h * 64 + 16 * (2 * par + ci) + r;
@@ -691,35 +739,55 @@
         }
 #pragma unroll
         for (int ks = 0; ks < 4; ++ks) {
-            const bf16x8 xg = *(const LAS bf16x8*)(Xl + (16 * tt + r) * 264 + 128 + ks * 32 + q4 * 8);
+            const bf16x8 xg = *(const bf16x8*)(Xg + (16 * tt + r) * 256 + 128 + ks * 32 + q4 * 8);
 #pragma unroll
             for (int ci = 0; ci < 2; ++ci) {
                 const bf16x8 yg = *(const bf16x8*)(W.g2t + (size_t)(h * 64 + 16 * (2 * par + ci) + r) * 128 + ks * 32 + q4 * 8);
                 aG[ci] = MFMA16(xg, yg, aG[ci]);
             }
         }
-#pragma unroll
-        for (int e = 0; e < 4; ++e) {
-            const int tl = 16 * tt + 4 * q4 + e, t = t0 + tl;
-            float ss = 0.f, bon = 0.f;
-#pragma unroll
-            for (int ci = 0; ci < 2; ++ci) {
-                const int cl_ = 16 * (2 * par + ci) + r, cc = h * 64 + cl_;
-                const float rv = shifted(P, t, 1024 + cc, W.mu[cc]);
-                const float kv = shifted(P, t, 1024 + 512 + cc, W.mu[512 + cc]);
-                const float vv = shifted(P, t, 1024 + 1024 + cc, W.mu[1024 + cc]);
-                const float xw = -(W.w0[cc] + aW[ci][e]);
-                const float sp = xw > 20.f ? xw : log1pf(__expf(xw));
+        float ssv[4] = {0.f, 0.f, 0.f, 0.f}, bonv[4] = {0.f, 0.f, 0.f, 0.f};
+#pragma unroll
+        for (int ci = 0; ci < 2; ++ci) {
+            const int cl_ = 16 * (2 * par + ci) + r, cc = h * 64 + cl_;
+            unsigned short rc[4], rp[4], kc[4], kpv[4], vc[4], vp[4];
+            float av4[4], kp4[4], rv4[4], vv4[4];
+            const float w0v = W.w0[cc], a0v = W.a0[cc], kkv = W.k_k[cc], kav = W.k_a[cc], rkv = W.r_k[cc], mur = W.mu[cc], muk = W.mu[512 + cc], muv = W.mu[1024 + cc];
+#pragma unroll
+            for (int e = 0; e < 4; ++e) {
+                const int t = t0 + 16 * tt + 4 * q4 + e;
+                const bf16* p = P + (size_t)t * EIN + 1024 + cc;
+                const bf16* pp = t > 0 ? p - EIN : p;
+                rc[e] = p[0]; kc[e] = p[512]; vc[e] = p[1024];
+                rp[e] = pp[0]; kpv[e] = pp[512]; vp[e] = pp[1024];
+            }
+#pragma unroll
+            for (int e = 0; e < 4; ++e) {
+                const int tl = 16 * tt + 4 * q4 + e, t = t0 + tl;
+                const float rcur = bf2f(rc[e]), kcur = bf2f(kc[e]), vcur = bf2f(vc[e]);
+                const float rprev = t > 0 ? bf2f(rp[e]) : 0.f, kprev = t > 0 ? bf2f(kpv[e]) : 0.f, vprev = t > 0 ? bf2f(vp[e]) : 0.f;
+                const float rv = rcur + (rprev - rcur) * mur;
+                const float kv = kcur + (kprev - kcur) * muk;
+                const float vv = vcur + (vprev - vcur) * muv;
+                const float xw = -(w0v + aW[ci][e]);
+                const float sp = xw > 20.f ? xw : (xw < -10.f ? __expf(xw) : __logf(1.0f + __expf(xw)));
                 const float ld = -__expf(-sp - 0.5f);
-                const float a = 1.0f / (1.0f + __expf(-(W.a0[cc] + aA[ci][e])));
-                const float kr = kv * W.k_k[cc];
-                const float kp = kv * (1.0f + (a - 1.0f) * W.k_a[cc]);
-                kr_[ci][e] = kr; a_[ci][e] = a; kp_[ci][e] = bf2f((bf16)f2bf(kp)); r_s[ci][e] = bf2f((bf16)f2bf(rv)); v_s[ci][e] = vv;
-                ss += kr * kr; bon += rv * kp * W.r_k[cc];
+                const float a = 1.0f / (1.0f + __expf(-(a0v + aA[ci][e])));
+                const float kr = kv * kkv;
+                const float kp = kv * (1.0f + (a - 1.0f) * kav);
+                kr_[ci][e] = kr; av4[e] = a; kp4[e] = kp; rv4[e] = rv; vv4[e] = vv;
+                ssv[e] += kr * kr; bonv[e] += rv * kp * rkv;
                 LDv[tl * 64 + cl_] = ld;
                 const size_t o = (size_t)t * BW + cc;
                 VV[o] = (bf16)f2bf(vv); GG[o] = (bf16)f2bf(aG[ci][e]);
             }
+            apk[ci][0] = pk2(av4[0], av4[1]); apk[ci][1] = pk2(av4[2], av4[3]); kpk[ci][0] = pk2(kp4[0], kp4[1]); kpk[ci][1] = pk2(kp4[2], kp4[3]);
+            rpk[ci][0] = pk2(rv4[0], rv4[1]); rpk[ci][1] = pk2(rv4[2], rv4[3]); vpk[ci][0] = pk2(vv4[0], vv4[1]); vpk[ci][1] = pk2(vv4[2], vv4[3]);
+        }
+#pragma unroll
+        for (int e = 0; e < 4; ++e) {
+            const int tl = 16 * tt + 4 * q4 + e;
+            float ss = ssv[e], bon = bonv[e];
 #pragma unroll
             for (int o = 1; o < 16; o <<= 1) { ss += __shfl_xor(ss, o); bon += __shfl_xor(bon, o); }
             if (r == 0) { SSP[tl * 2 + par] = ss; SSP[128 + tl * 2 + par] = bon; }
@@ -741,23 +809,26 @@
         for (int ci = 0; ci < 2; ++ci) {
             const int k = 16 * (2 * par + ci) + r;
             const float clL = CL[63 * 64 + k];
-            float bh[4], kh[4], vq[4];
+            float bh[4], kh[4];
 #pragma unroll
             for (int e = 0; e < 4; ++e) {
                 const int tl = 16 * tt + 4 * q4 + e;
                 const float inv = 1.0f / sqrtf(fmaxf(SSP[tl * 2] + SSP[tl * 2 + 1], 1e-24f));
                 const float kk = bf2f((bf16)f2bf(kr_[ci][e] * inv));
-                const float bb = bf2f((bf16)f2bf(kk * a_[ci][e]));
+                const float a_e = (e & 1) ? __uint_as_float(apk[ci][e >> 1] & 0xffff0000u) : __uint_as_float(apk[ci][e >> 1] << 16);
+                const float kp_e = (e & 1) ? __uint_as_float(kpk[ci][e >> 1] & 0xffff0000u) : __uint_as_float(kpk[ci][e >> 1] << 16);
+                const float r_e = (e & 1) ? __uint_as_float(rpk[ci][e >> 1] & 0xffff0000u) : __uint_as_float(rpk[ci][e >> 1] << 16);
+                const float bb = bf2f((bf16)f2bf(kk * a_e));
                 const float cl = CL[tl * 64 + k], clp = tl > 0 ? CL[(tl - 1) * 64 + k] : 0.f;
                 const float en = __expf(-cl), eh = __expf(clL - cl);
-                AT[tl * 72 + k] = (bf16)f2bf(-kk * __expf(clp)); RT[tl * 72 + k] = (bf16)f2bf(r_s[ci][e] * __expf(cl));
-                BT[tl * 72 + k] = (bf16)f2bf(bb * en); KT[tl * 72 + k] = (bf16)f2bf(kp_[ci][e] * en);
-                bh[e] = bb * eh; kh[e] = kp_[ci][e] * eh; vq[e] = v_s[ci][e];
+                AT[tl * 72 + k] = (bf16)f2bf(-kk * __expf(clp)); RT[tl * 72 + k] = (bf16)f2bf(r_e * __expf(cl));
+                BT[tl * 72 + k] = (bf16)f2bf(bb * en); KT[tl * 72 + k] = (bf16)f2bf(kp_e * en);
+                bh[e] = bb * eh; kh[e] = kp_e * eh;
             }
             const int tb = 16 * tt + 4 * q4;
             v2u w; w.x = pk2(bh[0], bh[1]); w.y = pk2(bh[2], bh[3]); *(LAS v2u*)(BHT + k * 72 + tb) = w;
             w.x = pk2(kh[0], kh[1]); w.y = pk2(kh[2], kh[3]); *(LAS v2u*)(KHT + k * 72 + tb) = w;
-            w.x = pk2(vq[0], vq[1]); w.y = pk2(vq[2], vq[3]); *(LAS v2u*)(VT + k * 72 + tb) = w;
+            w.x = vpk[ci][0]; w.y = vpk[ci][1]; *(LAS v2u*)(VT + k * 72 + tb) = w;
         }
     }
     __syncthreads();
@@ -920,6 +991,7 @@
             }
     }
     __syncthreads();
+    }
 }
 
 struct ScanOps { bf16x8 pf[4][2]; f32x4 sl[4]; };
@@ -936,50 +1008,75 @@
         }
     }
 }
-__device__ __forceinline__ void scan_step(const ScanOps& o, int c, int it, int v, int q4, int lane, LAS unsigned char* lds, bf16* SC) {
-    volatile LAS int* flag = (volatile LAS int*)(lds + 16384);
-    LAS v4u* slot_in = (LAS v4u*)(lds + (c & 1) * 8192);
-    LAS v4u* slot_out = (LAS v4u*)(lds + ((c + 1) & 1) * 8192);
-    while (*flag != c) __builtin_amdgcn_s_sleep(1);
-    asm volatile("" ::: "memory");
-    const v4u h0 = slot_in[lane], h1 = slot_in[64 + lane], l0 = slot_in[128 + lane], l1 = slot_in[192 + lane];
-    { bf16* sc = SC + ((size_t)it * 64 + v) * 64 + 4 * q4;
-      v2u w; w.x = h0.x; w.y = h0.y; *(v2u*)(sc) = w; w.x = h0.z; w.y = h0.w; *(v2u*)(sc + 16) = w;
-      w.x = h1.x; w.y = h1.y; *(v2u*)(sc + 32) = w; w.x = h1.z; w.y = h1.w; *(v2u*)(sc + 48) = w; }
-    const bf16x8 sh0 = __builtin_bit_cast(bf16x8, h0), sh1 = __builtin_bit_cast(bf16x8, h1), sl0 = __builtin_bit_cast(bf16x8, l0), sl1 = __builtin_bit_cast(bf16x8, l1);
-    unsigned hw[4][2], lw[4][2];
+constexpr int SCAN_NS = 8, SCAN_SLOT = 12288, SCAN_FLAGS = SCAN_NS * SCAN_SLOT;
+__device__ __forceinline__ void scan_slot_write(const ScanOps& o, LAS unsigned char* slot, int lane) {
+    LAS v4u* p = (LAS v4u*)slot;
 #pragma unroll
     for (int kt = 0; kt < 4; ++kt) {
-        f32x4 n = o.sl[kt];
-        n = MFMA16(o.pf[kt][0], sh0, n); n = MFMA16(o.pf[kt][1], sh1, n);
-        n = MFMA16(o.pf[kt][0], sl0, n); n = MFMA16(o.pf[kt][1], sl1, n);
-        hw[kt][0] = pk2(n[0], n[1]); hw[kt][1] = pk2(n[2], n[3]);
-        lw[kt][0] = pk2(n[0] - __uint_as_float(hw[kt][0] << 16), n[1] - __uint_as_float(hw[kt][0] & 0xffff0000u));
-        lw[kt][1] = pk2(n[2] - __uint_as_float(hw[kt][1] << 16), n[3] - __uint_as_float(hw[kt][1] & 0xffff0000u));
-    }
-    v4u o0, o1, o2, o3;
-    o0.x = hw[0][0]; o0.y = hw[0][1]; o0.z = hw[1][0]; o0.w = hw[1][1];
-    o1.x = hw[2][0]; o1.y = hw[2][1]; o1.z = hw[3][0]; o1.w = hw[3][1];
-    o2.x = lw[0][0]; o2.y = lw[0][1]; o2.z = lw[1][0]; o2.w = lw[1][1];
-    o3.x = lw[2][0]; o3.y = lw[2][1]; o3.z = lw[3][0]; o3.w = lw[3][1];
-    slot_out[lane] = o0; slot_out[64 + lane] = o1; slot_out[128 + lane] = o2; slot_out[192 + lane] = o3;
-    asm volatile("s_waitcnt lgkmcnt(0)" ::: "memory");
-    if (lane == 0) *flag = c + 1;
+        p[(2 * kt) * 64 + lane] = __builtin_bit_cast(v4u, o.pf[kt][0]); p[(2 * kt + 1) * 64 + lane] = __builtin_bit_cast(v4u, o.pf[kt][1]);
+        p[(8 + kt) * 64 + lane] = __builtin_bit_cast(v4u, o.sl[kt]);
+    }
 }
 __device__ __forceinline__ void rwkv_state_scan_wg(LAS unsigned char* lds, int hv, int tid, int wave, int lane, const bf16* PMT, const float* SLOC, bf16* SC) {
     const int h = hv >> 2, vt = hv & 3, r = lane & 15, q4 = lane >> 4, v = 16 * vt + r;
     constexpr int NC = M / 64;
-    for (int i = tid; i < 16384 / 4 + 16; i += 512) ((LAS unsigned*)lds)[i] = 0u;
-    __syncthreads();
-    ScanOps A, B;
-    scan_ops_load(A, wave * 8 + h, v, r, q4, PMT, SLOC);
-    scan_ops_load(B, (wave + 8) * 8 + h, v, r, q4, PMT, SLOC);
-    for (int j = 0; j < NC / 8; j += 2) {
-        const int cA = wave + 8 * j, cB = cA + 8;
-        scan_step(A, cA, cA * 8 + h, v, q4, lane, lds, SC);
-        if (j + 2 < NC / 8) scan_ops_load(A, (cA + 16) * 8 + h, v, r, q4, PMT, SLOC);
-        scan_step(B, cB, cB * 8 + h, v, q4, lane, lds, SC);
-        if (j + 3 < NC / 8) scan_ops_load(B, (cB + 16) * 8 + h, v, r, q4, PMT, SLOC);
+    volatile LAS int* ready = (volatile LAS int*)(lds + SCAN_FLAGS);
+    volatile LAS int* consumed = (volatile LAS int*)(lds + SCAN_FLAGS + 64);
+    if (tid < 32) ((LAS int*)(lds + SCAN_FLAGS))[tid] = 0;
+    __syncthreads();
+    if (wave == 0) {
+        unsigned hw[4][2], lw[4][2];
+#pragma unroll
+        for (int kt = 0; kt < 4; ++kt) { hw[kt][0] = 0u; hw[kt][1] = 0u; lw[kt][0] = 0u; lw[kt][1] = 0u; }
+        for (int c = 0; c < NC; ++c) {
+            const int sl = c & (SCAN_NS - 1);
+            while (ready[sl] != c + 1) { }
+            asm volatile("" ::: "memory");
+            const LAS v4u* p = (const LAS v4u*)(lds + sl * SCAN_SLOT);
+            v4u pf[4][2], s4[4];
+#pragma unroll
+            for (int kt = 0; kt < 4; ++kt) { pf[kt][0] = p[(2 * kt) * 64 + lane]; pf[kt][1] = p[(2 * kt + 1) * 64 + lane]; s4[kt] = p[(8 + kt) * 64 + lane]; }
+            asm volatile("s_waitcnt lgkmcnt(0)" ::: "memory");
+            if (lane == 0) *consumed = c + 1;
+            { bf16* sc = SC + ((size_t)(c * 8 + h) * 64 + v) * 64 + 4 * q4;
+#pragma unroll
+              for (int kt = 0; kt < 4; ++kt) { v2u w; w.x = hw[kt][0]; w.y = hw[kt][1]; *(v2u*)(sc + 16 * kt) = w; } }
+            v4u a0, a1, b0, b1;
+            a0.x = hw[0][0]; a0.y = hw[0][1]; a0.z = hw[1][0]; a0.w = hw[1][1]; a1.x = hw[2][0]; a1.y = hw[2][1]; a1.z = hw[3][0]; a1.w = hw[3][1];
+            b0.x = lw[0][0]; b0.y = lw[0][1]; b0.z = lw[1][0]; b0.w = lw[1][1]; b1.x = lw[2][0]; b1.y = lw[2][1]; b1.z = lw[3][0]; b1.w = lw[3][1];
+            const bf16x8 sh0 = __builtin_bit_cast(bf16x8, a0), sh1 = __builtin_bit_cast(bf16x8, a1), sl0 = __builtin_bit_cast(bf16x8, b0), sl1 = __builtin_bit_cast(bf16x8, b1);
+#pragma unroll
+            for (int kt = 0; kt < 4; ++kt) {
+                f32x4 n = __builtin_bit_cast(f32x4, s4[kt]);
+                const bf16x8 p0 = __builtin_bit_cast(bf16x8, pf[kt][0]), p1 = __builtin_bit_cast(bf16x8, pf[kt][1]);
+                n = MFMA16(p0, sh0, n); n = MFMA16(p1, sh1, n); n = MFMA16(p0, sl0, n); n = MFMA16(p1, sl1, n);
+                hw[kt][0] = pk2(n[0], n[1]); hw[kt][1] = pk2(n[2], n[3]);
+                lw[kt][0] = pk2(n[0] - __uint_as_float(hw[kt][0] << 16), n[1] - __uint_as_float(hw[kt][0] & 0xffff0000u));
+                lw[kt][1] = pk2(n[2] - __uint_as_float(hw[kt][1] << 16), n[3] - __uint_as_float(hw[kt][1] & 0xffff0000u));
+            }
+        }
+    } else {
+        const int j = wave - 1;
+        ScanOps A, B;
+        if (j < NC) scan_ops_load(A, j * 8 + h, v, r, q4, PMT, SLOC);
+        if (j + 7 < NC) scan_ops_load(B, (j + 7) * 8 + h, v, r, q4, PMT, SLOC);
+        for (int c = j; c < NC; c += 14) {
+            while (*consumed < c - (SCAN_NS - 1)) { }
+            asm volatile("" ::: "memory");
+            scan_slot_write(A, lds + (c & (SCAN_NS - 1)) * SCAN_SLOT, lane);
+            asm volatile("s_waitcnt lgkmcnt(0)" ::: "memory");
+            if (lane == 0) ready[c & (SCAN_NS - 1)] = c + 1;
+            if (c + 14 < NC) scan_ops_load(A, (c + 14) * 8 + h, v, r, q4, PMT, SLOC);
+            const int c2 = c + 7;
+            if (c2 < NC) {
+                while (*consumed < c2 - (SCAN_NS - 1)) { }
+                asm volatile("" ::: "memory");
+                scan_slot_write(B, lds + (c2 & (SCAN_NS - 1)) * SCAN_SLOT, lane);
+                asm volatile("s_waitcnt lgkmcnt(0)" ::: "memory");
+                if (lane == 0) ready[c2 & (SCAN_NS - 1)] = c2 + 1;
+                if (c2 + 14 < NC) scan_ops_load(B, (c2 + 14) * 8 + h, v, r, q4, PMT, SLOC);
+            }
+        }
     }
     __syncthreads();
 }
@@ -1094,7 +1191,7 @@
     __syncthreads();
 }
 struct Args { const float* in[28]; float* out; unsigned char* ws; };
-#define GRID_SYNC() xcd_barrier(xbar)
+#define GRID_SYNC() do { XcdBarrier b_; b_.bar = (unsigned*)args.ws; b_.x = xb_xcc_id(); b_.st = (volatile LAS unsigned*)(lds + LDS_BYTES - 64); xcd_barrier(b_); } while (0)
 #define PHASE_VARS int tid = threadIdx.x; asm volatile("" : "+v"(tid)); const int lane = tid & 63; const int wave = __builtin_amdgcn_readfirstlane(tid >> 6); \
     int G = gridDim.x; asm volatile("" : "+s"(G)); int bx = blockIdx.x; asm volatile("" : "+s"(bx)); const int gw = bx * NWAVES + wave, NGW = G * NWAVES; (void)lane; (void)gw; (void)NGW; (void)tid
 #define WSP(T, off) ((T*)(args.ws + (off)))
@@ -1131,7 +1228,7 @@
     LAS unsigned char* lds = (LAS unsigned char*)lds_raw;
     if (threadIdx.x < 16) ((LAS unsigned*)(lds + LDS_BYTES - 64))[threadIdx.x] = 0u;
     __syncthreads();
-    const XcdBarrier xbar = xcd_barrier_post((unsigned*)args.ws, (volatile LAS unsigned*)(lds + LDS_BYTES - 64));
+    (void)xcd_barrier_post((unsigned*)args.ws, (volatile LAS unsigned*)(lds + LDS_BYTES - 64));
 
     { PHASE_VARS;
     {
@@ -1159,7 +1256,7 @@
     GRID_SYNC();
     { PHASE_VARS;
         RwkvW W{args.in[7], args.in[8], args.in[10], args.in[13], args.in[14], args.in[15], W2T, A2T, G2T};
-        for (int it = bx; it < (M / 64) * 8; it += G) rwkv_chunk_item(lds, it, tid, wave, lane, P, W, VV, GG, BS, PMT, SLOC, QTB, OLT);
+        for (int ck = bx; ck < M / 64; ck += G) rwkv_chunk_block(lds, ck, tid, wave, lane, P, W, VV, GG, BS, PMT, SLOC, QTB, OLT, WSP(bf16, WS_WA));
     }
     GRID_SYNC();
     { PHASE_VARS;
```
